# Kernel tuning notes

Measured on AMD Instinct MI355X. Metric: run time of the kernel, lower is better.

Reference implementation:

```python
"""Hybrid bidirectional encoder layer (Hymba-style parallel head groups) applied to two request groups with shared weights.

Inputs : x_prompt (BATCH, SEQ, D_MODEL), x_sample (DEC_BATCH, DEC_SEQ, D_MODEL), then all parameters.
Outputs: (y_prompt (BATCH, SEQ, D_MODEL), y_sample (DEC_BATCH, DEC_SEQ, D_MODEL)).

Per sequence: prepend 16 learned meta tokens, input LayerNorm, then DEPTH layers of
  h <- LN1(alpha*h + W_out[ SSD-group(h) ; MLA-group(h) ])   (one combined input projection)
  h <- LN2(alpha*h + PEER(h))
and drop the meta positions.
"""
import math
import jax, jax.numpy as jnp
from jax import lax

D_MODEL = 1024
BATCH = 8
SEQ = 2048
DEPTH = 1
DEC_BATCH = 16
DEC_SEQ = 2048

N_META = 16
SSM_HEADS = 16
SSM_HEAD_DIM = 64
D_SSM = SSM_HEADS * SSM_HEAD_DIM
SSM_GROUPS = 2
HEADS_PER_GROUP = SSM_HEADS // SSM_GROUPS
D_STATE = 128
D_CONV = 5
D_CONV_CH = D_SSM + 2 * SSM_GROUPS * D_STATE
CHUNK = 128
META_PAD = CHUNK - N_META
MLA_HEADS = 8
QK_NOPE_DIM = 64
QK_ROPE_DIM = 32
V_HEAD_DIM = 64
Q_LORA_RANK = 384
KV_LORA_RANK = 256
D_ATTN = MLA_HEADS * V_HEAD_DIM
ROPE_THETA = 10000.0
Q_BLOCK = 128
D_MIX = D_SSM + D_ATTN
SPLIT_Z = D_SSM
SPLIT_XBC = SPLIT_Z + D_CONV_CH
SPLIT_DT = SPLIT_XBC + 2 * SSM_HEADS
SPLIT_CQ = SPLIT_DT + Q_LORA_RANK
SPLIT_CKV = SPLIT_CQ + KV_LORA_RANK
D_IN_PROJ = SPLIT_CKV + QK_ROPE_DIM
PEER_HEADS = 8
N_KEYS = 128
N_EXPERTS = N_KEYS * N_KEYS
PEER_TOPK = 16
D_KEY = 256
D_SUBKEY = D_KEY // 2
PEER_BLOCK = 256
DEEPNORM_ALPHA = (2.0 * DEPTH) ** 0.25
DEEPNORM_BETA = (8.0 * DEPTH) ** -0.25
EPS = 1e-5


def layer_norm(x, g, b):
    xf = x.astype(jnp.float32)
    mu = jnp.mean(xf, -1, keepdims=True)
    var = jnp.mean(jnp.square(xf - mu), -1, keepdims=True)
    return ((xf - mu) * lax.rsqrt(var + EPS) * g.astype(jnp.float32) + b.astype(jnp.float32)).astype(x.dtype)


def rms_norm(x, g):
    xf = x.astype(jnp.float32)
    ms = jnp.mean(jnp.square(xf), -1, keepdims=True)
    return (xf * lax.rsqrt(ms + EPS) * g.astype(jnp.float32)).astype(x.dtype)


def depthwise_conv(x, w, bias):
    c = x.shape[-1]
    y = lax.conv_general_dilated(x, w[:, None, :].astype(x.dtype), window_strides=(1,),
                                 padding=[(D_CONV // 2, D_CONV // 2)],
                                 dimension_numbers=("NWC", "WIO", "NWC"), feature_group_count=c)
    return y + bias.astype(x.dtype)


def segsum(a):
    t = a.shape[-1]
    cs = jnp.cumsum(a, -1)
    d = cs[..., :, None] - cs[..., None, :]
    mask = jnp.tril(jnp.ones((t, t), dtype=bool))
    return jnp.where(mask, d, -jnp.inf)


def ssd_chunked(xdt, da, bm, cm):
    """Chunked state-space-duality scan (one direction, zero initial state).
    xdt (b, Lp, G, Hg, P) = dt * x;  da (b, Lp, G, Hg) = dt * A (float32);  bm, cm (b, Lp, G, N)."""
    b, lp = xdt.shape[:2]
    nc = lp // CHUNK
    x = xdt.reshape(b, nc, CHUNK, SSM_GROUPS, HEADS_PER_GROUP, SSM_HEAD_DIM)
    bc = bm.reshape(b, nc, CHUNK, SSM_GROUPS, D_STATE)
    cc = cm.reshape(b, nc, CHUNK, SSM_GROUPS, D_STATE)
    a = da.reshape(b, nc, CHUNK, SSM_GROUPS, HEADS_PER_GROUP).transpose(0, 3, 4, 1, 2)
    a_cs = jnp.cumsum(a, -1)
    lmat = jnp.exp(segsum(a))
    cb = jnp.einsum("bclgn,bcsgn->bcgls", cc, bc)
    y_diag = jnp.einsum("bcgls,bghcls,bcsghp->bclghp", cb, lmat, x)
    decay_states = jnp.exp(a_cs[..., -1:] - a_cs)
    states = jnp.einsum("bclgn,bghcl,bclghp->bcghpn", bc, decay_states, x)
    states = jnp.concatenate([jnp.zeros_like(states[:, :1]), states], axis=1)
    a_last = jnp.pad(a_cs[..., -1], ((0, 0), (0, 0), (0, 0), (1, 0)))
    chunk_decay = jnp.exp(segsum(a_last))
    new_states = jnp.einsum("bghzc,bcghpn->bzghpn", chunk_decay, states)
    prev_states = new_states[:, :-1]
    y_off = jnp.einsum("bclgn,bcghpn,bghcl->bclghp", cc, prev_states, jnp.exp(a_cs))
    return (y_diag + y_off).reshape(b, lp, SSM_GROUPS, HEADS_PER_GROUP, SSM_HEAD_DIM)


def rope_tables(pos):
    half = QK_ROPE_DIM // 2
    inv = ROPE_THETA ** (-jnp.arange(half, dtype=jnp.float32) / half)
    ang = pos[:, None] * inv[None, :]
    return jnp.cos(ang), jnp.sin(ang)


def apply_rope(x, cos, sin):
    x1, x2 = jnp.split(x, 2, axis=-1)
    return jnp.concatenate([x1 * cos - x2 * sin, x1 * sin + x2 * cos], -1).astype(x.dtype)


def block_attention(q_nope, q_rope, k_nope, k_rope, v):
    """Bidirectional MLA attention swept over 128-query blocks.
    q_nope (b,L,H,dn), q_rope (b,L,H,dr), k_nope (b,L,H,dn), k_rope (b,L,dr) shared, v (b,L,H,dv)."""
    b, l, h, _ = q_nope.shape
    nb = -(-l // Q_BLOCK)
    pad = nb * Q_BLOCK - l

    def to_blocks(t):
        t = jnp.pad(t, ((0, 0), (0, pad), (0, 0), (0, 0)))
        return t.reshape(b, nb, Q_BLOCK, h, t.shape[-1]).transpose(1, 0, 2, 3, 4)

    scale = 1.0 / math.sqrt(QK_NOPE_DIM + QK_ROPE_DIM)

    def one_block(qb):
        qn, qr = qb
        s = jnp.einsum("bqhd,bkhd->bhqk", qn, k_nope) + jnp.einsum("bqhr,bkr->bhqk", qr, k_rope)
        pr = jax.nn.softmax(s.astype(jnp.float32) * scale, axis=-1)
        return jnp.einsum("bhqk,bkhd->bqhd", pr.astype(v.dtype), v)

    o = lax.map(one_block, (to_blocks(q_nope), to_blocks(q_rope)))
    return o.transpose(1, 0, 2, 3, 4).reshape(b, nb * Q_BLOCK, h, V_HEAD_DIM)[:, :l]


def pad_front(t):
    return jnp.pad(t, [(0, 0), (META_PAD, 0)] + [(0, 0)] * (t.ndim - 2))


def hybrid_mixer(h, pos, p):
    """Parallel head groups: SSD group (16 heads) and MLA group (8 heads) from one combined projection."""
    b, l, _ = h.shape
    proj = h @ p["w_in"]
    z = proj[..., :SPLIT_Z]
    xbc = proj[..., SPLIT_Z:SPLIT_XBC]
    dt_raw = proj[..., SPLIT_XBC:SPLIT_DT].astype(jnp.float32)
    c_q = proj[..., SPLIT_DT:SPLIT_CQ]
    c_kv = proj[..., SPLIT_CQ:SPLIT_CKV]
    k_rope = proj[..., SPLIT_CKV:]

    xbc = jax.nn.silu(depthwise_conv(xbc, p["conv_w"], p["conv_b"]))
    xs = xbc[..., :D_SSM].reshape(b, l, SSM_GROUPS, HEADS_PER_GROUP, SSM_HEAD_DIM)
    bm = xbc[..., D_SSM:D_SSM + SSM_GROUPS * D_STATE].reshape(b, l, SSM_GROUPS, D_STATE)
    cm = xbc[..., D_SSM + SSM_GROUPS * D_STATE:].reshape(b, l, SSM_GROUPS, D_STATE)
    gh = (SSM_GROUPS, HEADS_PER_GROUP)
    dt_f = jax.nn.softplus(dt_raw[..., :SSM_HEADS] + p["dt_bias_fwd"].astype(jnp.float32)).reshape(b, l, *gh)
    dt_b = jax.nn.softplus(dt_raw[..., SSM_HEADS:] + p["dt_bias_bwd"].astype(jnp.float32)).reshape(b, l, *gh)
    a_f = -jnp.exp(p["a_log_fwd"].astype(jnp.float32)).reshape(gh)
    a_b = -jnp.exp(p["a_log_bwd"].astype(jnp.float32)).reshape(gh)
    xs_p, bm_p, cm_p = pad_front(xs), pad_front(bm), pad_front(cm)
    dt_f_p, dt_b_p = pad_front(dt_f), pad_front(dt_b)
    y_f = ssd_chunked(xs_p * dt_f_p[..., None], dt_f_p * a_f, bm_p, cm_p)
    flip = lambda t: jnp.flip(t, axis=1)
    y_b = flip(ssd_chunked(flip(xs_p * dt_b_p[..., None]), flip(dt_b_p * a_b), flip(bm_p), flip(cm_p)))
    y = (y_f + y_b)[:, META_PAD:] + p["d_skip"].astype(jnp.float32).reshape(*gh, 1) * xs
    y = y.reshape(b, l, D_SSM).astype(h.dtype)
    y_ssm = rms_norm(y * jax.nn.silu(z), p["ssm_norm_g"])

    q = (rms_norm(c_q, p["q_norm_g"]) @ p["w_uq"]).reshape(b, l, MLA_HEADS, QK_NOPE_DIM + QK_ROPE_DIM)
    kv = (rms_norm(c_kv, p["kv_norm_g"]) @ p["w_ukv"]).reshape(b, l, MLA_HEADS, QK_NOPE_DIM + V_HEAD_DIM)
    cos, sin = rope_tables(pos)
    q_nope = q[..., :QK_NOPE_DIM]
    q_rope = apply_rope(q[..., QK_NOPE_DIM:], cos[:, None, :], sin[:, None, :])
    k_nope = kv[..., :QK_NOPE_DIM]
    v = kv[..., QK_NOPE_DIM:]
    k_rope = apply_rope(k_rope, cos, sin)
    o = block_attention(q_nope, q_rope, k_nope, k_rope, v).reshape(b, l, D_ATTN)
    y_attn = rms_norm(o.astype(h.dtype), p["attn_norm_g"])

    return jnp.concatenate([y_ssm, y_attn], axis=-1) @ p["w_out"]


def peer_ffn(h, p):
    """Product-key retrieval of single-neuron experts, 8 heads, top-16 per head."""
    b, l, d = h.shape
    t = b * l
    nblk = -(-t // PEER_BLOCK)
    xt = jnp.pad(h.reshape(t, d), ((0, nblk * PEER_BLOCK - t), (0, 0))).reshape(nblk, PEER_BLOCK, d)
    w_q, sub_keys, u_tab, v_tab = p["peer_w_query"], p["peer_sub_keys"], p["peer_u"], p["peer_v"]

    def block(xb):
        q = (xb @ w_q).reshape(PEER_BLOCK, PEER_HEADS, 2, D_SUBKEY)
        s1 = jnp.einsum("thd,hnd->thn", q[:, :, 0], sub_keys[0]).astype(jnp.float32)
        s2 = jnp.einsum("thd,hnd->thn", q[:, :, 1], sub_keys[1]).astype(jnp.float32)
        v1, i1 = lax.top_k(s1, PEER_TOPK)
        v2, i2 = lax.top_k(s2, PEER_TOPK)
        cand = (v1[..., :, None] + v2[..., None, :]).reshape(PEER_BLOCK, PEER_HEADS, PEER_TOPK * PEER_TOPK)
        cidx = (i1[..., :, None] * N_KEYS + i2[..., None, :]).reshape(PEER_BLOCK, PEER_HEADS, PEER_TOPK * PEER_TOPK)
        top_s, sel = lax.top_k(cand, PEER_TOPK)
        experts = jnp.take_along_axis(cidx, sel, axis=-1)
        g = jax.nn.softmax(top_s, axis=-1)
        u = jnp.take(u_tab, experts, axis=0)
        act = jax.nn.gelu(jnp.einsum("thkd,td->thk", u, xb).astype(jnp.float32), approximate=False)
        ve = jnp.take(v_tab, experts, axis=0)
        return jnp.einsum("thk,thkd->td", (g * act).astype(ve.dtype), ve)

    out = lax.map(block, xt).reshape(nblk * PEER_BLOCK, d)[:t]
    return out.reshape(b, l, d).astype(h.dtype)


def encode(x, meta_tokens, ln_in_g, ln_in_b, layer_params):
    b, s, _ = x.shape
    meta = jnp.broadcast_to(meta_tokens.astype(x.dtype)[None], (b, N_META, D_MODEL))
    h = layer_norm(jnp.concatenate([meta, x], axis=1), ln_in_g, ln_in_b)
    pos = jnp.arange(s + N_META, dtype=jnp.float32)
    for li in range(DEPTH):
        p = {k: w[li] for k, w in layer_params.items()}
        h = layer_norm(DEEPNORM_ALPHA * h + hybrid_mixer(h, pos, p), p["ln1_g"], p["ln1_b"])
        h = layer_norm(DEEPNORM_ALPHA * h + peer_ffn(h, p), p["ln2_g"], p["ln2_b"])
    return h[:, N_META:]


def setup_inputs(seed: int = 0) -> dict:
    key = jax.random.key(seed)
    ks = jax.random.split(key, 32)
    nrm = lambda k, shape, s: jax.random.normal(k, shape, jnp.float32) * s
    gain = lambda k, n: 1.0 + 0.02 * jax.random.normal(k, (DEPTH, n), jnp.float32)
    bias = lambda k, n: 0.02 * jax.random.normal(k, (DEPTH, n), jnp.float32)

    def dt_bias(k):
        dt = jnp.exp(jax.random.uniform(k, (DEPTH, SSM_HEADS), jnp.float32, math.log(1e-3), math.log(1e-1)))
        return dt + jnp.log(-jnp.expm1(-dt))

    return {
        "x_prompt": jax.random.normal(ks[0], (BATCH, SEQ, D_MODEL), jnp.float32),
        "x_sample": jax.random.normal(ks[1], (DEC_BATCH, DEC_SEQ, D_MODEL), jnp.float32),
        "meta_tokens": nrm(ks[2], (N_META, D_MODEL), 1.0),
        "ln_in_g": 1.0 + 0.02 * jax.random.normal(ks[3], (D_MODEL,), jnp.float32),
        "ln_in_b": 0.02 * jax.random.normal(ks[4], (D_MODEL,), jnp.float32),
        "w_in": nrm(ks[5], (DEPTH, D_MODEL, D_IN_PROJ), D_MODEL ** -0.5),
        "conv_w": nrm(ks[6], (DEPTH, D_CONV, D_CONV_CH), D_CONV ** -0.5),
        "conv_b": bias(ks[7], D_CONV_CH),
        "dt_bias_fwd": dt_bias(ks[8]),
        "dt_bias_bwd": dt_bias(ks[9]),
        "a_log_fwd": jnp.log(jax.random.uniform(ks[10], (DEPTH, SSM_HEADS), jnp.float32, 1.0, 16.0)),
        "a_log_bwd": jnp.log(jax.random.uniform(ks[11], (DEPTH, SSM_HEADS), jnp.float32, 1.0, 16.0)),
        "d_skip": gain(ks[12], SSM_HEADS),
        "ssm_norm_g": gain(ks[13], D_SSM),
        "q_norm_g": gain(ks[14], Q_LORA_RANK),
        "w_uq": nrm(ks[15], (DEPTH, Q_LORA_RANK, MLA_HEADS * (QK_NOPE_DIM + QK_ROPE_DIM)), Q_LORA_RANK ** -0.5),
        "kv_norm_g": gain(ks[16], KV_LORA_RANK),
        "w_ukv": nrm(ks[17], (DEPTH, KV_LORA_RANK, MLA_HEADS * (QK_NOPE_DIM + V_HEAD_DIM)), KV_LORA_RANK ** -0.5),
        "attn_norm_g": gain(ks[18], D_ATTN),
        "w_out": nrm(ks[19], (DEPTH, D_MIX, D_MODEL), DEEPNORM_BETA * D_MIX ** -0.5),
        "ln1_g": gain(ks[20], D_MODEL),
        "ln1_b": bias(ks[21], D_MODEL),
        "peer_w_query": nrm(ks[22], (DEPTH, D_MODEL, PEER_HEADS * D_KEY), D_MODEL ** -0.5),
        "peer_sub_keys": nrm(ks[23], (DEPTH, 2, PEER_HEADS, N_KEYS, D_SUBKEY), D_SUBKEY ** -0.5),
        "peer_u": nrm(ks[24], (DEPTH, N_EXPERTS, D_MODEL), D_MODEL ** -0.5),
        "peer_v": nrm(ks[25], (DEPTH, N_EXPERTS, D_MODEL), DEEPNORM_BETA * PEER_HEADS ** -0.5),
        "ln2_g": gain(ks[26], D_MODEL),
        "ln2_b": bias(ks[27], D_MODEL),
    }


def reference(x_prompt, x_sample, meta_tokens, ln_in_g, ln_in_b, w_in, conv_w, conv_b,
              dt_bias_fwd, dt_bias_bwd, a_log_fwd, a_log_bwd, d_skip, ssm_norm_g,
              q_norm_g, w_uq, kv_norm_g, w_ukv, attn_norm_g, w_out, ln1_g, ln1_b,
              peer_w_query, peer_sub_keys, peer_u, peer_v, ln2_g, ln2_b):
    layer_params = dict(w_in=w_in, conv_w=conv_w, conv_b=conv_b, dt_bias_fwd=dt_bias_fwd,
                        dt_bias_bwd=dt_bias_bwd, a_log_fwd=a_log_fwd, a_log_bwd=a_log_bwd,
                        d_skip=d_skip, ssm_norm_g=ssm_norm_g, q_norm_g=q_norm_g, w_uq=w_uq,
                        kv_norm_g=kv_norm_g, w_ukv=w_ukv, attn_norm_g=attn_norm_g, w_out=w_out,
                        ln1_g=ln1_g, ln1_b=ln1_b, peer_w_query=peer_w_query,
                        peer_sub_keys=peer_sub_keys, peer_u=peer_u, peer_v=peer_v,
                        ln2_g=ln2_g, ln2_b=ln2_b)
    y_prompt = encode(x_prompt, meta_tokens, ln_in_g, ln_in_b, layer_params)
    y_sample = encode(x_sample, meta_tokens, ln_in_g, ln_in_b, layer_params)
    return (y_prompt, y_sample)
```

## Files before the change

### kernel.hip

```cpp
#include <hip/hip_runtime.h>
#include <hip/hip_cooperative_groups.h>
#include <cstdio>
#include <cstdint>
namespace cg = cooperative_groups;

typedef unsigned short bf16_t;
typedef short bf16x8 __attribute__((ext_vector_type(8)));
typedef float f32x4 __attribute__((ext_vector_type(4)));
typedef float f32x16 __attribute__((ext_vector_type(16)));
typedef unsigned u32x4 __attribute__((ext_vector_type(4)));
typedef unsigned u32x2 __attribute__((ext_vector_type(2)));

#define NTHREADS 512
#define LAS __attribute__((address_space(3)))
constexpr int DM = 1024;
constexpr int NSEQ = 24, SEQ = 2048, NMETA = 16, LSEQ = 2064;
constexpr int TX = NSEQ * SEQ;
constexpr int TM = TX + NMETA;
constexpr int TP = 49408;
constexpr int LP = 2176, NCH = 17, MPAD = 112;
constexpr int DINP = 3328;
constexpr float EPS = 1e-5f;
constexpr float ALPHA = 1.189207115002721f;
constexpr size_t LDS_BYTES = 160 * 1024;

struct Params {
  const float *x_prompt, *x_sample, *meta, *ln_in_g, *ln_in_b, *w_in, *conv_w, *conv_b,
      *dt_bias_f, *dt_bias_b, *a_log_f, *a_log_b, *d_skip, *ssm_norm_g, *q_norm_g, *w_uq, *kv_norm_g, *w_ukv,
      *attn_norm_g, *w_out, *ln1_g, *ln1_b, *peer_wq, *peer_sk, *peer_u, *peer_v, *ln2_g, *ln2_b;
  float* out;
  bf16_t *h0, *WinT, *WuqT, *WkT, *WvT, *WoutT, *WpT, *z, *xbc_raw, *rest, *cqn, *ckvn, *kr;
  float *dtv, *Pv, *Atot;
  bf16_t *XT, *Cm, *Bm, *BmT;
  bf16_t *q, *Kb, *vT, *o, *Y, *Yb2, *ycat, *h1;
  unsigned char *Uq, *Vq;
  unsigned char* h1q;
  float *su, *sv, *sx;
  bf16_t* pd;
  bf16_t* pre2;
  unsigned char* cq;
  float* csc;
  unsigned* bar;
  bf16_t* pre;
  unsigned short* experts;
  float* gates;
};

__device__ __forceinline__ int phase_tid() { int t = threadIdx.x; asm volatile("" : "+v"(t)); return t; }
__device__ __forceinline__ void lds_barrier() {
  asm volatile("s_waitcnt lgkmcnt(0)" ::: "memory");
  __builtin_amdgcn_s_barrier();
  asm volatile("" ::: "memory");
}
__device__ __forceinline__ float bf2f(bf16_t v) { return __uint_as_float(((unsigned)v) << 16); }
__device__ __forceinline__ float bflo(unsigned v) { return __uint_as_float(v << 16); }
__device__ __forceinline__ float bfhi(unsigned v) { return __uint_as_float(v & 0xffff0000u); }
typedef __bf16 bf16x2_t __attribute__((ext_vector_type(2)));
typedef float f32x2_t __attribute__((ext_vector_type(2)));
__device__ __forceinline__ unsigned pk_bf16(float lo, float hi) {
  f32x2_t f = {lo, hi};
  bf16x2_t b = __builtin_convertvector(f, bf16x2_t);
  return __builtin_bit_cast(unsigned, b);
}
__device__ __forceinline__ bf16_t f2bf(float f) { return (bf16_t)(pk_bf16(f, 0.f) & 0xffffu); }
__device__ __forceinline__ float wave_sum(float v) {
#pragma unroll
  for (int o = 32; o >= 1; o >>= 1) v += __shfl_xor(v, o);
  return v;
}
__device__ __forceinline__ void fast_sincos(float ang, float& sn, float& cs) {
  const float r = __builtin_amdgcn_fractf(ang * 0.15915494309189535f);
  sn = __builtin_amdgcn_sinf(r); cs = __builtin_amdgcn_cosf(r);
}
__device__ __forceinline__ float silu_f(float x) { return x * __builtin_amdgcn_rcpf(1.f + __expf(-x)); }
__device__ __forceinline__ int row_of(int seq, int pos) { return pos < NMETA ? TX + pos : seq * SEQ + pos - NMETA; }
__device__ __forceinline__ bf16x8 as_bf16x8(u32x4 v) { return __builtin_bit_cast(bf16x8, v); }

__device__ void transpose_convert(const float* in, bf16_t* out, int R, int C, int CP, char* smem) {
  float* tile = (float*)smem;
  const int tr = (R + 63) / 64, tc = (CP + 63) / 64;
  for (int t = blockIdx.x; t < tr * tc; t += gridDim.x) {
    const int r0 = (t / tc) * 64, c0 = (t % tc) * 64;
    __syncthreads();
    for (int i = phase_tid(); i < 4096; i += NTHREADS) {
      int r = i >> 6, c = i & 63;
      float v = 0.f;
      if (r0 + r < R && c0 + c < C) v = in[(size_t)(r0 + r) * C + c0 + c];
      tile[r * 65 + c] = v;
    }
    __syncthreads();
    for (int i = phase_tid(); i < 4096; i += NTHREADS) {
      int c = i >> 6, r = i & 63;
      if (r0 + r < R && c0 + c < CP) out[(size_t)(c0 + c) * R + r0 + r] = f2bf(tile[r * 65 + c]);
    }
  }
}

__device__ void fold_peer(const Params& p, char* smem) {
  float* wq_s = (float*)smem;
  float* sk_s = wq_s + 32 * 128;
  for (int item = blockIdx.x; item < 16 * 32; item += gridDim.x) {
    const int hj2 = item >> 5, k0 = (item & 31) * 32;
    const int h = hj2 >> 1, j = hj2 & 1;
    const float* skp = p.peer_sk + (size_t)(j * 8 + h) * 128 * 128;
    __syncthreads();
    for (int i = phase_tid(); i < 32 * 128; i += NTHREADS) {
      int k = i >> 7, d = i & 127;
      wq_s[i] = p.peer_wq[(size_t)(k0 + k) * 2048 + hj2 * 128 + d];
    }
    for (int i = phase_tid(); i < 128 * 128; i += NTHREADS) {
      int n = i >> 7, d = i & 127;
      sk_s[n * 129 + d] = skp[i];
    }
    __syncthreads();
    const int n = phase_tid() & 127, kq = phase_tid() >> 7;
    float acc[8];
#pragma unroll
    for (int i = 0; i < 8; ++i) acc[i] = 0.f;
    for (int d = 0; d < 128; ++d) {
      float s = sk_s[n * 129 + d];
#pragma unroll
      for (int i = 0; i < 8; ++i) acc[i] += wq_s[(kq * 8 + i) * 128 + d] * s;
    }
    u32x4 v;
    v[0] = pk_bf16(acc[0], acc[1]); v[1] = pk_bf16(acc[2], acc[3]);
    v[2] = pk_bf16(acc[4], acc[5]); v[3] = pk_bf16(acc[6], acc[7]);
    *(u32x4*)(p.WpT + (size_t)(hj2 * 128 + n) * 1024 + k0 + kq * 8) = v;
  }
}

__device__ void ln_in_phase(const Params& p) {
  const int lane = phase_tid() & 63, wid = phase_tid() >> 6;
  const int stride = gridDim.x * 8;
  auto src_of = [&](int row) -> const float* {
    return row < 8 * SEQ ? p.x_prompt + (size_t)row * DM : row < TX ? p.x_sample + (size_t)(row - 8 * SEQ) * DM : p.meta + (size_t)(row - TX) * DM;
  };
  int row = blockIdx.x * 8 + wid;
  f32x4 nx[4];
  if (row < TM) { const float* sp = src_of(row);
#pragma unroll
    for (int c = 0; c < 4; ++c) nx[c] = *(const f32x4*)(sp + c * 256 + lane * 4); }
  for (; row < TP; row += stride) {
    bf16_t* dst = p.h0 + (size_t)row * DM;
    if (row >= TM) {
      u32x4 zv = {0u, 0u, 0u, 0u};
      *(u32x4*)(dst + lane * 8) = zv; *(u32x4*)(dst + 512 + lane * 8) = zv;
      continue;
    }
    float v[16];
#pragma unroll
    for (int c = 0; c < 4; ++c)
#pragma unroll
      for (int j = 0; j < 4; ++j) v[c * 4 + j] = nx[c][j];
    if (row + stride < TM) { const float* sp = src_of(row + stride);
#pragma unroll
      for (int c = 0; c < 4; ++c) nx[c] = *(const f32x4*)(sp + c * 256 + lane * 4); }
    float s = 0.f;
#pragma unroll
    for (int j = 0; j < 16; ++j) s += v[j];
    const float mu = wave_sum(s) * (1.f / DM);
    float s2 = 0.f;
#pragma unroll
    for (int j = 0; j < 16; ++j) { float d = v[j] - mu; s2 += d * d; }
    const float rstd = rsqrtf(wave_sum(s2) * (1.f / DM) + EPS);
#pragma unroll
    for (int c = 0; c < 4; ++c) {
      const f32x4 g = *(const f32x4*)(p.ln_in_g + c * 256 + lane * 4), bb = *(const f32x4*)(p.ln_in_b + c * 256 + lane * 4);
      float o[4];
#pragma unroll
      for (int j = 0; j < 4; ++j) o[j] = (v[c * 4 + j] - mu) * rstd * g[j] + bb[j];
      *(u32x2*)(dst + c * 256 + lane * 4) = (u32x2){pk_bf16(o[0], o[1]), pk_bf16(o[2], o[3])};
    }
  }
}

__device__ __forceinline__ u32x4 pack8(const float (&v)[8]) {
  u32x4 w;
  w[0] = pk_bf16(v[0], v[1]); w[1] = pk_bf16(v[2], v[3]); w[2] = pk_bf16(v[4], v[5]); w[3] = pk_bf16(v[6], v[7]);
  return w;
}
__device__ __forceinline__ unsigned fkey(float f) {
  unsigned u = __float_as_uint(f);
  return u ^ (((unsigned)((int)u >> 31)) | 0x80000000u);
}
__device__ __forceinline__ float keyf(unsigned k) {
  unsigned u = (k & 0x80000000u) ? (k ^ 0x80000000u) : ~k;
  return __uint_as_float(u);
}
__device__ __forceinline__ void sort16_desc(unsigned (&v)[16]) {
  { unsigned _h = max(v[0], v[13]); v[13] = min(v[0], v[13]); v[0] = _h; }
  { unsigned _h = max(v[1], v[12]); v[12] = min(v[1], v[12]); v[1] = _h; }
  { unsigned _h = max(v[2], v[15]); v[15] = min(v[2], v[15]); v[2] = _h; }
  { unsigned _h = max(v[3], v[14]); v[14] = min(v[3], v[14]); v[3] = _h; }
  { unsigned _h = max(v[4], v[8]); v[8] = min(v[4], v[8]); v[4] = _h; }
  { unsigned _h = max(v[5], v[6]); v[6] = min(v[5], v[6]); v[5] = _h; }
  { unsigned _h = max(v[7], v[11]); v[11] = min(v[7], v[11]); v[7] = _h; }
  { unsigned _h = max(v[9], v[10]); v[10] = min(v[9], v[10]); v[9] = _h; }
  { unsigned _h = max(v[0], v[5]); v[5] = min(v[0], v[5]); v[0] = _h; }
  { unsigned _h = max(v[1], v[7]); v[7] = min(v[1], v[7]); v[1] = _h; }
  { unsigned _h = max(v[2], v[9]); v[9] = min(v[2], v[9]); v[2] = _h; }
  { unsigned _h = max(v[3], v[4]); v[4] = min(v[3], v[4]); v[3] = _h; }
  { unsigned _h = max(v[6], v[13]); v[13] = min(v[6], v[13]); v[6] = _h; }
  { unsigned _h = max(v[8], v[14]); v[14] = min(v[8], v[14]); v[8] = _h; }
  { unsigned _h = max(v[10], v[15]); v[15] = min(v[10], v[15]); v[10] = _h; }
  { unsigned _h = max(v[11], v[12]); v[12] = min(v[11], v[12]); v[11] = _h; }
  { unsigned _h = max(v[0], v[1]); v[1] = min(v[0], v[1]); v[0] = _h; }
  { unsigned _h = max(v[2], v[3]); v[3] = min(v[2], v[3]); v[2] = _h; }
  { unsigned _h = max(v[4], v[5]); v[5] = min(v[4], v[5]); v[4] = _h; }
  { unsigned _h = max(v[6], v[8]); v[8] = min(v[6], v[8]); v[6] = _h; }
  { unsigned _h = max(v[7], v[9]); v[9] = min(v[7], v[9]); v[7] = _h; }
  { unsigned _h = max(v[10], v[11]); v[11] = min(v[10], v[11]); v[10] = _h; }
  { unsigned _h = max(v[12], v[13]); v[13] = min(v[12], v[13]); v[12] = _h; }
  { unsigned _h = max(v[14], v[15]); v[15] = min(v[14], v[15]); v[14] = _h; }
  { unsigned _h = max(v[0], v[2]); v[2] = min(v[0], v[2]); v[0] = _h; }
  { unsigned _h = max(v[1], v[3]); v[3] = min(v[1], v[3]); v[1] = _h; }
  { unsigned _h = max(v[4], v[10]); v[10] = min(v[4], v[10]); v[4] = _h; }
  { unsigned _h = max(v[5], v[11]); v[11] = min(v[5], v[11]); v[5] = _h; }
  { unsigned _h = max(v[6], v[7]); v[7] = min(v[6], v[7]); v[6] = _h; }
  { unsigned _h = max(v[8], v[9]); v[9] = min(v[8], v[9]); v[8] = _h; }
  { unsigned _h = max(v[12], v[14]); v[14] = min(v[12], v[14]); v[12] = _h; }
  { unsigned _h = max(v[13], v[15]); v[15] = min(v[13], v[15]); v[13] = _h; }
  { unsigned _h = max(v[1], v[2]); v[2] = min(v[1], v[2]); v[1] = _h; }
  { unsigned _h = max(v[3], v[12]); v[12] = min(v[3], v[12]); v[3] = _h; }
  { unsigned _h = max(v[4], v[6]); v[6] = min(v[4], v[6]); v[4] = _h; }
  { unsigned _h = max(v[5], v[7]); v[7] = min(v[5], v[7]); v[5] = _h; }
  { unsigned _h = max(v[8], v[10]); v[10] = min(v[8], v[10]); v[8] = _h; }
  { unsigned _h = max(v[9], v[11]); v[11] = min(v[9], v[11]); v[9] = _h; }
  { unsigned _h = max(v[13], v[14]); v[14] = min(v[13], v[14]); v[13] = _h; }
  { unsigned _h = max(v[1], v[4]); v[4] = min(v[1], v[4]); v[1] = _h; }
  { unsigned _h = max(v[2], v[6]); v[6] = min(v[2], v[6]); v[2] = _h; }
  { unsigned _h = max(v[5], v[8]); v[8] = min(v[5], v[8]); v[5] = _h; }
  { unsigned _h = max(v[7], v[10]); v[10] = min(v[7], v[10]); v[7] = _h; }
  { unsigned _h = max(v[9], v[13]); v[13] = min(v[9], v[13]); v[9] = _h; }
  { unsigned _h = max(v[11], v[14]); v[14] = min(v[11], v[14]); v[11] = _h; }
  { unsigned _h = max(v[2], v[4]); v[4] = min(v[2], v[4]); v[2] = _h; }
  { unsigned _h = max(v[3], v[6]); v[6] = min(v[3], v[6]); v[3] = _h; }
  { unsigned _h = max(v[9], v[12]); v[12] = min(v[9], v[12]); v[9] = _h; }
  { unsigned _h = max(v[11], v[13]); v[13] = min(v[11], v[13]); v[11] = _h; }
  { unsigned _h = max(v[3], v[5]); v[5] = min(v[3], v[5]); v[3] = _h; }
  { unsigned _h = max(v[6], v[8]); v[8] = min(v[6], v[8]); v[6] = _h; }
  { unsigned _h = max(v[7], v[9]); v[9] = min(v[7], v[9]); v[7] = _h; }
  { unsigned _h = max(v[10], v[12]); v[12] = min(v[10], v[12]); v[10] = _h; }
  { unsigned _h = max(v[3], v[4]); v[4] = min(v[3], v[4]); v[3] = _h; }
  { unsigned _h = max(v[5], v[6]); v[6] = min(v[5], v[6]); v[5] = _h; }
  { unsigned _h = max(v[7], v[8]); v[8] = min(v[7], v[8]); v[7] = _h; }
  { unsigned _h = max(v[9], v[10]); v[10] = min(v[9], v[10]); v[9] = _h; }
  { unsigned _h = max(v[11], v[12]); v[12] = min(v[11], v[12]); v[11] = _h; }
  { unsigned _h = max(v[6], v[7]); v[7] = min(v[6], v[7]); v[6] = _h; }
  { unsigned _h = max(v[8], v[9]); v[9] = min(v[8], v[9]); v[8] = _h; }
}
__device__ __forceinline__ void merge16_desc(unsigned (&v)[16], const unsigned (&o)[16]) {
  v[0] = max(v[0], o[15]);
  v[1] = max(v[1], o[14]);
  v[2] = max(v[2], o[13]);
  v[3] = max(v[3], o[12]);
  v[4] = max(v[4], o[11]);
  v[5] = max(v[5], o[10]);
  v[6] = max(v[6], o[9]);
  v[7] = max(v[7], o[8]);
  v[8] = max(v[8], o[7]);
  v[9] = max(v[9], o[6]);
  v[10] = max(v[10], o[5]);
  v[11] = max(v[11], o[4]);
  v[12] = max(v[12], o[3]);
  v[13] = max(v[13], o[2]);
  v[14] = max(v[14], o[1]);
  v[15] = max(v[15], o[0]);
  { unsigned _h = max(v[0], v[8]); v[8] = min(v[0], v[8]); v[0] = _h; }
  { unsigned _h = max(v[1], v[9]); v[9] = min(v[1], v[9]); v[1] = _h; }
  { unsigned _h = max(v[2], v[10]); v[10] = min(v[2], v[10]); v[2] = _h; }
  { unsigned _h = max(v[3], v[11]); v[11] = min(v[3], v[11]); v[3] = _h; }
  { unsigned _h = max(v[4], v[12]); v[12] = min(v[4], v[12]); v[4] = _h; }
  { unsigned _h = max(v[5], v[13]); v[13] = min(v[5], v[13]); v[5] = _h; }
  { unsigned _h = max(v[6], v[14]); v[14] = min(v[6], v[14]); v[6] = _h; }
  { unsigned _h = max(v[7], v[15]); v[15] = min(v[7], v[15]); v[7] = _h; }
  { unsigned _h = max(v[0], v[4]); v[4] = min(v[0], v[4]); v[0] = _h; }
  { unsigned _h = max(v[1], v[5]); v[5] = min(v[1], v[5]); v[1] = _h; }
  { unsigned _h = max(v[2], v[6]); v[6] = min(v[2], v[6]); v[2] = _h; }
  { unsigned _h = max(v[3], v[7]); v[7] = min(v[3], v[7]); v[3] = _h; }
  { unsigned _h = max(v[8], v[12]); v[12] = min(v[8], v[12]); v[8] = _h; }
  { unsigned _h = max(v[9], v[13]); v[13] = min(v[9], v[13]); v[9] = _h; }
  { unsigned _h = max(v[10], v[14]); v[14] = min(v[10], v[14]); v[10] = _h; }
  { unsigned _h = max(v[11], v[15]); v[15] = min(v[11], v[15]); v[11] = _h; }
  { unsigned _h = max(v[0], v[2]); v[2] = min(v[0], v[2]); v[0] = _h; }
  { unsigned _h = max(v[1], v[3]); v[3] = min(v[1], v[3]); v[1] = _h; }
  { unsigned _h = max(v[4], v[6]); v[6] = min(v[4], v[6]); v[4] = _h; }
  { unsigned _h = max(v[5], v[7]); v[7] = min(v[5], v[7]); v[5] = _h; }
  { unsigned _h = max(v[8], v[10]); v[10] = min(v[8], v[10]); v[8] = _h; }
  { unsigned _h = max(v[9], v[11]); v[11] = min(v[9], v[11]); v[9] = _h; }
  { unsigned _h = max(v[12], v[14]); v[14] = min(v[12], v[14]); v[12] = _h; }
  { unsigned _h = max(v[13], v[15]); v[15] = min(v[13], v[15]); v[13] = _h; }
  { unsigned _h = max(v[0], v[1]); v[1] = min(v[0], v[1]); v[0] = _h; }
  { unsigned _h = max(v[2], v[3]); v[3] = min(v[2], v[3]); v[2] = _h; }
  { unsigned _h = max(v[4], v[5]); v[5] = min(v[4], v[5]); v[4] = _h; }
  { unsigned _h = max(v[6], v[7]); v[7] = min(v[6], v[7]); v[6] = _h; }
  { unsigned _h = max(v[8], v[9]); v[9] = min(v[8], v[9]); v[8] = _h; }
  { unsigned _h = max(v[10], v[11]); v[11] = min(v[10], v[11]); v[10] = _h; }
  { unsigned _h = max(v[12], v[13]); v[13] = min(v[12], v[13]); v[12] = _h; }
  { unsigned _h = max(v[14], v[15]); v[15] = min(v[14], v[15]); v[14] = _h; }
}
#define TOPK_INSERT_FROM(V, X, J0) { _Pragma("unroll") for (int _j = (J0); _j < 16; ++_j) { unsigned _hi = max(V[_j], X); X = min(V[_j], X); V[_j] = _hi; } }
#define TOPK_INSERT(V, X) { _Pragma("unroll") for (int _j = 0; _j < 16; ++_j) { unsigned _hi = max(V[_j], X); X = min(V[_j], X); V[_j] = _hi; } }

namespace pg8 {
constexpr int BM = 256, BK = 64, HALF = 128, HTB = HALF * BK * 2, STAGE_BYTES = 8 * HTB, NXCD = 8, WGM = 8;
__device__ __forceinline__ int lds_byte(int r, int c) { const int st = (r >> 4) * 2 + (c >> 5), rr = r & 15, cc = c & 31, ob = rr * 64 + cc * 2; return st * 1024 + (ob ^ (((ob >> 9) & 1) << 5)); }
__device__ __forceinline__ void stage_rc(int b, int& R, int& C) { const int st = b / 1024, sb = b % 1024, swz = sb ^ (((sb >> 9) & 1) << 5); R = (st >> 1) * 16 + swz / 64; C = (st & 1) * 32 + (swz % 64) / 2; }
__device__ __forceinline__ int perm32(int rho) { const int n = rho >> 4, i = rho & 15; return 8 * (i >> 2) + 4 * n + (i & 3); }
struct Unit { int pm, pn; };
struct Gemm { const bf16_t* A; const bf16_t* Bt; int M, N, K; };
struct StaticOrder {
  int nM, nN, nwg, G, c;
  __device__ void init(int M, int N, int G_, int c_) { nM = M / BM; nN = N / BM; nwg = nM * nN; G = G_; c = c_; }
  __device__ bool next(int i, Unit& u) const {
    const long L = (long)i * G + c; if (L >= nwg) return false;
    int wgid = (int)L; { const int q = nwg / NXCD, r = nwg % NXCD, xcd = wgid % NXCD, off = wgid / NXCD; wgid = (xcd < r ? xcd * (q + 1) : r * (q + 1) + (xcd - r) * q) + off; }
    const int nig = WGM * nN, gid = wgid / nig, fm = gid * WGM, gsz = (nM - fm) < WGM ? (nM - fm) : WGM;
    u.pm = fm + ((wgid % nig) % gsz); u.pn = (wgid % nig) / gsz; return true;
  }
  __device__ __forceinline__ void a_ready(const Unit&) const {}
  __device__ __forceinline__ void done(const Unit&) const {}
};
template <class Epi, class Sched>
__device__ __forceinline__ void gemm_phase(LAS unsigned char* lds, const Gemm g, const Sched& S, const Epi& E) {
  const int tid = phase_tid(), wid = __builtin_amdgcn_readfirstlane(tid >> 6), lane = tid & 63, wr = wid >> 2, wc = wid & 3, fr = lane & 15, fq = lane >> 4;
  const int K = g.K, nt = K / BK;
  unsigned voffA[2], voffB[2];
#pragma unroll
  for (int i = 0; i < 2; ++i) { int R, C; stage_rc(tid * 16 + i * 8192, R, C); const int Rb = Epi::PERM ? ((R & ~31) + perm32(R & 31)) : R;
    voffA[i] = (unsigned)(R * K + C) * 2u; voffB[i] = (unsigned)(Rb * K + C) * 2u; }
  const size_t kstep = (size_t)(BK * 2);
  const size_t hstep = (size_t)HALF * K * 2;
  const size_t tstep = 2 * hstep;
  const unsigned ldsw = (unsigned)wid * 1024u;
  const int aoff = lds_byte(wr * 64 + fr, fq * 8), boff = lds_byte(wc * 32 + fr, fq * 8);
#define PG8_SA(b, h) (((b) * 2 + (h)) * HTB)
#define PG8_SB(b, h) ((4 + (b) * 2 + (h)) * HTB)
#define PG8_STAGE(bufoff, gbase, voff) do { _Pragma("unroll") for (int _i = 0; _i < 2; ++_i) \
    __builtin_amdgcn_global_load_lds((const unsigned*)((const char*)(gbase) + (voff)[_i]), (LAS unsigned*)(lds + (bufoff) + ldsw + _i * 8192), 16, 0, 0); } while (0)
#define PG8_LDA(dst, b, h) do { _Pragma("unroll") for (int m = 0; m < 4; ++m) _Pragma("unroll") for (int k = 0; k < 2; ++k) dst[m][k] = *(const LAS bf16x8*)(lds + PG8_SA(b, h) + aoff + m * 2048 + k * 1024); } while (0)
#define PG8_LDB(dst, b, h) do { _Pragma("unroll") for (int n = 0; n < 2; ++n) _Pragma("unroll") for (int k = 0; k < 2; ++k) dst[n][k] = *(const LAS bf16x8*)(lds + PG8_SB(b, h) + boff + n * 2048 + k * 1024); } while (0)
#define PG8_MMA(ai, bj, At, Bt) do { __builtin_amdgcn_s_setprio(1); _Pragma("unroll") for (int m = 0; m < 4; ++m) _Pragma("unroll") for (int n = 0; n < 2; ++n) _Pragma("unroll") for (int k = 0; k < 2; ++k) \
    acc[ai][bj][m][n] = __builtin_amdgcn_mfma_f32_16x16x32_bf16(Bt[n][k], At[m][k], acc[ai][bj][m][n], 0, 0, 0); __builtin_amdgcn_s_setprio(0); } while (0)
#define PG8_WAIT_V(n) asm volatile("s_waitcnt vmcnt(" #n ")" ::: "memory")
#define PG8_WAIT_L(n) asm volatile("s_waitcnt lgkmcnt(" #n ")" ::: "memory")
#define PG8_BAR __builtin_amdgcn_s_barrier()
#define PG8_SCHED __builtin_amdgcn_sched_barrier(0)
  Unit cur, nxt; int ui = 0;
  if (!S.next(0, cur)) return;
  f32x4 acc[2][2][4][2];
#pragma unroll
  for (int a = 0; a < 2; ++a)
#pragma unroll
    for (int b = 0; b < 2; ++b)
#pragma unroll
      for (int m = 0; m < 4; ++m)
#pragma unroll
        for (int n = 0; n < 2; ++n) acc[a][b][m][n] = (f32x4){0.f, 0.f, 0.f, 0.f};
  bf16x8 At[4][2], B0[2][2], B1[2][2];
  const char* cA = (const char*)g.A + (size_t)cur.pm * tstep; const char* cB = (const char*)g.Bt + (size_t)cur.pn * tstep;
  S.a_ready(cur);
  PG8_STAGE(PG8_SB(0, 0), cB, voffB); PG8_STAGE(PG8_SA(0, 0), cA, voffA); PG8_STAGE(PG8_SB(0, 1), cB + hstep, voffB); PG8_STAGE(PG8_SA(0, 1), cA + hstep, voffA);
  if (wr == 1) PG8_BAR;
  PG8_WAIT_V(4); PG8_BAR;
  PG8_STAGE(PG8_SB(1, 0), cB + kstep, voffB); PG8_STAGE(PG8_SA(1, 0), cA + kstep, voffA); PG8_STAGE(PG8_SB(1, 1), cB + hstep + kstep, voffB);
  PG8_WAIT_V(6); PG8_BAR;
  for (;;) {
    const bool has_next = S.next(ui + 1, nxt);
    const char* nA = has_next ? (const char*)g.A + (size_t)nxt.pm * tstep : cA; const char* nB = has_next ? (const char*)g.Bt + (size_t)nxt.pn * tstep : cB;
    for (int t = 0; t < nt; t += 2) {
      const bool last = (t == nt - 2);
      const char* a1 = cA + (size_t)(t + 1) * kstep;
      const char* a2 = last ? nA : cA + (size_t)(t + 2) * kstep; const char* b2 = last ? nB : cB + (size_t)(t + 2) * kstep;
      const char* a3 = a2 + kstep; const char* b3 = b2 + kstep;
      if (last && has_next) S.a_ready(nxt);
      PG8_LDB(B0, 0, 0); PG8_SCHED; PG8_LDA(At, 0, 0); PG8_STAGE(PG8_SA(1, 1), a1 + hstep, voffA);
      PG8_WAIT_L(8); PG8_BAR; PG8_WAIT_L(0); PG8_MMA(0, 0, At, B0); PG8_BAR; PG8_SCHED;
      PG8_LDB(B1, 0, 1); PG8_STAGE(PG8_SB(0, 0), b2, voffB);
      PG8_BAR; PG8_WAIT_L(0); PG8_MMA(0, 1, At, B1); PG8_BAR;
      PG8_LDA(At, 0, 1); PG8_STAGE(PG8_SA(0, 0), a2, voffA);
      PG8_BAR; PG8_WAIT_L(0); PG8_MMA(1, 0, At, B0); PG8_BAR; PG8_SCHED;
      PG8_STAGE(PG8_SB(0, 1), b2 + hstep, voffB);
      PG8_WAIT_V(6); PG8_BAR; PG8_MMA(1, 1, At, B1); PG8_BAR;
      PG8_LDB(B0, 1, 0); PG8_SCHED; PG8_LDA(At, 1, 0); PG8_STAGE(PG8_SA(0, 1), a2 + hstep, voffA);
      PG8_WAIT_L(8); PG8_BAR; PG8_WAIT_L(0); PG8_MMA(0, 0, At, B0); PG8_BAR; PG8_SCHED;
      PG8_LDB(B1, 1, 1); PG8_STAGE(PG8_SB(1, 0), b3, voffB);
      PG8_BAR; PG8_WAIT_L(0); PG8_MMA(0, 1, At, B1); PG8_BAR;
      PG8_LDA(At, 1, 1); PG8_STAGE(PG8_SA(1, 0), a3, voffA);
      PG8_BAR; PG8_WAIT_L(0); PG8_MMA(1, 0, At, B0); PG8_BAR; PG8_SCHED;
      PG8_STAGE(PG8_SB(1, 1), b3 + hstep, voffB);
      PG8_WAIT_V(6); PG8_BAR; PG8_MMA(1, 1, At, B1); PG8_BAR;
    }
    if constexpr (!Epi::AFTER_DRAIN) { E(acc, cur, wr, wc, fr, fq); S.done(cur); }
    if (!has_next) break;
#pragma unroll
    for (int a = 0; a < 2; ++a)
#pragma unroll
      for (int b = 0; b < 2; ++b)
#pragma unroll
        for (int m = 0; m < 4; ++m)
#pragma unroll
          for (int n = 0; n < 2; ++n) acc[a][b][m][n] = (f32x4){0.f, 0.f, 0.f, 0.f};
    cur = nxt; cA = nA; cB = nB; ++ui;
  }
  PG8_WAIT_V(0);
  if (wr == 0) PG8_BAR;
  PG8_BAR;
  if constexpr (Epi::AFTER_DRAIN) { E.fused(acc, cur, wr, wc, fr, fq, (char*)lds); S.done(cur); }
#undef PG8_SA
#undef PG8_SB
#undef PG8_STAGE
#undef PG8_LDA
#undef PG8_LDB
#undef PG8_MMA
#undef PG8_WAIT_V
#undef PG8_WAIT_L
#undef PG8_BAR
#undef PG8_SCHED
}
struct EpiBf16S {
  static constexpr bool PERM = true, AFTER_DRAIN = false;
  bf16_t* d0; int ld0; int c0; bf16_t* d1; int ld1; int c1; bf16_t* d2; int ld2;
  __device__ __forceinline__ void operator()(const f32x4 (&acc)[2][2][4][2], const Unit& u, int wr, int wc, int fr, int fq) const {
    const int colt = u.pn * BM;
    bf16_t* base; int ld;
    if (colt < c0) { base = d0 + colt; ld = ld0; } else if (colt < c1) { base = d1 + (colt - c0); ld = ld1; } else { base = d2 + (colt - c1); ld = ld2; }
    const int L = fq * 16 + fr;
    const int srcl = ((L & 3) * 16 + (L >> 2)) * 4;
    const int row0 = u.pm * BM + wr * 64 + (L >> 2), col0 = wc * 32 + 8 * (L & 3);
#pragma unroll
    for (int ai = 0; ai < 2; ++ai)
#pragma unroll
      for (int m = 0; m < 4; ++m) {
        bf16_t* rowp = base + (size_t)(row0 + ai * HALF + m * 16) * ld + col0;
#pragma unroll
        for (int bj = 0; bj < 2; ++bj) {
          const f32x4 v0 = acc[ai][bj][m][0], v1 = acc[ai][bj][m][1];
          u32x4 w; w[0] = pk_bf16(v0[0], v0[1]); w[1] = pk_bf16(v0[2], v0[3]); w[2] = pk_bf16(v1[0], v1[1]); w[3] = pk_bf16(v1[2], v1[3]);
          u32x4 x;
#pragma unroll
          for (int k = 0; k < 4; ++k) x[k] = (unsigned)__builtin_amdgcn_ds_bpermute(srcl, (int)w[k]);
          *(u32x4*)(rowp + bj * HALF) = x;
        }
      }
  }
};
struct EpiOutRes {
  static constexpr bool PERM = true, AFTER_DRAIN = false;
  bf16_t* pre; const bf16_t* h0;
  __device__ __forceinline__ void operator()(const f32x4 (&acc)[2][2][4][2], const Unit& u, int wr, int wc, int fr, int fq) const {
    const int row0 = u.pm * BM + wr * 64 + fr, col0 = u.pn * BM + wc * 32 + 8 * fq;
#pragma unroll
    for (int ai = 0; ai < 2; ++ai)
#pragma unroll
      for (int m = 0; m < 4; ++m) {
        const size_t off = (size_t)(row0 + ai * HALF + m * 16) * 1024 + col0;
#pragma unroll
        for (int bj = 0; bj < 2; ++bj) {
          const size_t o = off + bj * HALF;
          const u32x4 h = *(const u32x4*)(h0 + o);
          const f32x4 v0 = acc[ai][bj][m][0], v1 = acc[ai][bj][m][1];
          u32x4 w;
          w[0] = pk_bf16(v0[0] + ALPHA * bflo(h[0]), v0[1] + ALPHA * bfhi(h[0]));
          w[1] = pk_bf16(v0[2] + ALPHA * bflo(h[1]), v0[3] + ALPHA * bfhi(h[1]));
          w[2] = pk_bf16(v1[0] + ALPHA * bflo(h[2]), v1[1] + ALPHA * bfhi(h[2]));
          w[3] = pk_bf16(v1[2] + ALPHA * bflo(h[3]), v1[3] + ALPHA * bfhi(h[3]));
          *(u32x4*)(pre + o) = w;
        }
      }
  }
};
struct OneUnit {
  Unit u;
  __device__ bool next(int i, Unit& o) const { if (i) return false; o = u; return true; }
  __device__ __forceinline__ void a_ready(const Unit&) const {}
  __device__ __forceinline__ void done(const Unit&) const {}
};
struct EpiPeerScore {
  static constexpr bool PERM = false, AFTER_DRAIN = true;
  unsigned short* experts; float* gates;
  static constexpr int LDC = 260;
  __device__ void fused(const f32x4 (&acc)[2][2][4][2], const Unit& u, int wr, int wc, int fr, int fq, char* smem) const {
    float* Ct = (float*)smem;
    unsigned char* ibase = (unsigned char*)smem + 128 * LDC * 4;
    const int tid = phase_tid();
    const int row = tid >> 2, j = (tid >> 1) & 1, half = tid & 1;
#pragma unroll
    for (int ai = 0; ai < 2; ++ai) {
#pragma unroll
      for (int bj = 0; bj < 2; ++bj)
#pragma unroll
        for (int m = 0; m < 4; ++m)
#pragma unroll
          for (int n = 0; n < 2; ++n)
            *(f32x4*)(Ct + (wr * 64 + m * 16 + fr) * LDC + bj * 128 + wc * 32 + n * 16 + 4 * fq) = acc[ai][bj][m][n];
      lds_barrier();
      unsigned v[16];
      const float* rowp = Ct + row * LDC + j * 128 + half * 64;
#pragma unroll
      for (int grp = 0; grp < 4; ++grp) {
        unsigned o[16];
#pragma unroll
        for (int c4 = 0; c4 < 4; ++c4) {
          f32x4 sv = *(const f32x4*)(rowp + grp * 16 + c4 * 4);
#pragma unroll
          for (int k = 0; k < 4; ++k) o[c4 * 4 + k] = (fkey(sv[k]) & ~127u) | (unsigned)(127 - (half * 64 + grp * 16 + c4 * 4 + k));
        }
        sort16_desc(o);
        if (grp == 0) {
#pragma unroll
          for (int k = 0; k < 16; ++k) v[k] = o[k];
        } else merge16_desc(v, o);
      }
      {
        unsigned o[16];
#pragma unroll
        for (int k = 0; k < 16; ++k) o[k] = __shfl_xor(v[k], 1);
        merge16_desc(v, o);
      }
      unsigned w[16];
#pragma unroll
      for (int k = 0; k < 16; ++k) w[k] = __shfl_xor(v[k], 2);
      unsigned v0[16], v1[16];
#pragma unroll
      for (int k = 0; k < 16; ++k) { unsigned a0 = v[k], b0 = w[k]; asm volatile("" : "+v"(a0), "+v"(b0)); v0[k] = j ? b0 : a0; v1[k] = j ? a0 : b0; }
      unsigned char* ib = ibase + row * 32;
      if ((tid & 3) == 0) {
#pragma unroll
        for (int q4 = 0; q4 < 4; ++q4) {
          unsigned x0 = 0u, x1 = 0u;
#pragma unroll
          for (int k = 0; k < 4; ++k) { x0 |= (127u - (v0[q4 * 4 + k] & 127u)) << (8 * k); x1 |= (127u - (v1[q4 * 4 + k] & 127u)) << (8 * k); }
          ((unsigned*)ib)[q4] = x0; ((unsigned*)ib)[4 + q4] = x1;
        }
      }
      float f1[16], f2[16];
#pragma unroll
      for (int k = 0; k < 16; ++k) { f1[k] = keyf(v0[k] & ~127u); f2[k] = keyf(v1[k] & ~127u); }
      unsigned c[16];
      {
        const int qd_ = tid & 3;
        const bool q1 = qd_ == 1, q2 = qd_ == 2, q3 = qd_ == 3;
        { const float xa = f1[0], xb = (q3 ? f2[3] : (q2 ? f2[2] : (q1 ? f2[1] : f2[0]))); const unsigned tg = (q3 ? 252u : (q2 ? 253u : (q1 ? 254u : 255u))); c[0] = (fkey(xa + xb) & ~255u) | tg; }
        { const float xa = f1[0], xb = (q3 ? f2[7] : (q2 ? f2[6] : (q1 ? f2[5] : f2[4]))); const unsigned tg = (q3 ? 248u : (q2 ? 249u : (q1 ? 250u : 251u))); c[1] = (fkey(xa + xb) & ~255u) | tg; }
        { const float xa = f1[0], xb = (q3 ? f2[11] : (q2 ? f2[10] : (q1 ? f2[9] : f2[8]))); const unsigned tg = (q3 ? 244u : (q2 ? 245u : (q1 ? 246u : 247u))); c[2] = (fkey(xa + xb) & ~255u) | tg; }
        { const float xa = f1[0], xb = (q3 ? f2[15] : (q2 ? f2[14] : (q1 ? f2[13] : f2[12]))); const unsigned tg = (q3 ? 240u : (q2 ? 241u : (q1 ? 242u : 243u))); c[3] = (fkey(xa + xb) & ~255u) | tg; }
        { const float xa = f1[1], xb = (q3 ? f2[3] : (q2 ? f2[2] : (q1 ? f2[1] : f2[0]))); const unsigned tg = (q3 ? 236u : (q2 ? 237u : (q1 ? 238u : 239u))); c[4] = (fkey(xa + xb) & ~255u) | tg; }
        { const float xa = f1[1], xb = (q3 ? f2[7] : (q2 ? f2[6] : (q1 ? f2[5] : f2[4]))); const unsigned tg = (q3 ? 232u : (q2 ? 233u : (q1 ? 234u : 235u))); c[5] = (fkey(xa + xb) & ~255u) | tg; }
        { const float xa = f1[2], xb = (q3 ? f2[3] : (q2 ? f2[2] : (q1 ? f2[1] : f2[0]))); const unsigned tg = (q3 ? 220u : (q2 ? 221u : (q1 ? 222u : 223u))); c[6] = (fkey(xa + xb) & ~255u) | tg; }
        { const float xa = (q3 ? f1[3] : (q2 ? f1[3] : (q1 ? f1[3] : f1[2]))), xb = (q3 ? f2[2] : (q2 ? f2[1] : (q1 ? f2[0] : f2[4]))); const unsigned tg = (q3 ? 205u : (q2 ? 206u : (q1 ? 207u : 219u))); c[7] = (fkey(xa + xb) & ~255u) | tg; }
        { const float xa = (q3 ? f1[4] : (q2 ? f1[4] : (q1 ? f1[4] : f1[3]))), xb = (q3 ? f2[2] : (q2 ? f2[1] : (q1 ? f2[0] : f2[3]))); const unsigned tg = (q3 ? 189u : (q2 ? 190u : (q1 ? 191u : 204u))); c[8] = (fkey(xa + xb) & ~255u) | tg; }
        { const float xa = (q3 ? f1[6] : (q2 ? f1[6] : f1[5])), xb = (q3 ? f2[1] : (q2 ? f2[0] : (q1 ? f2[1] : f2[0]))); const unsigned tg = (q3 ? 158u : (q2 ? 159u : (q1 ? 174u : 175u))); c[9] = (fkey(xa + xb) & ~255u) | tg; }
        { const float xa = (q3 ? f1[9] : (q2 ? f1[8] : f1[7])), xb = (q3 ? f2[0] : (q2 ? f2[0] : (q1 ? f2[1] : f2[0]))); const unsigned tg = (q3 ? 111u : (q2 ? 127u : (q1 ? 142u : 143u))); c[10] = (fkey(xa + xb) & ~255u) | tg; }
        { const float xa = (q3 ? f1[13] : (q2 ? f1[12] : (q1 ? f1[11] : f1[10]))), xb = f2[0]; const unsigned tg = (q3 ? 47u : (q2 ? 63u : (q1 ? 79u : 95u))); c[11] = (fkey(xa + xb) & ~255u) | tg; }
        { const float xa = (q3 ? -3.0e38f : (q2 ? -3.0e38f : (q1 ? f1[15] : f1[14]))), xb = (q3 ? 0.f : (q2 ? 0.f : f2[0])); const unsigned tg = (q3 ? 0u : (q2 ? 0u : (q1 ? 15u : 31u))); c[12] = (fkey(xa + xb) & ~255u) | tg; }
        c[13] = 0u; c[14] = 0u; c[15] = 0u;
        sort16_desc(c);
        unsigned o[16];
#pragma unroll
        for (int k = 0; k < 16; ++k) o[k] = __shfl_xor(c[k], 1);
        merge16_desc(c, o);
#pragma unroll
        for (int k = 0; k < 16; ++k) o[k] = __shfl_xor(c[k], 2);
        merge16_desc(c, o);
      }
      float e[16];
      const float mx = keyf(c[0] & ~255u);
      float sum = 0.f;
#pragma unroll
      for (int k = 0; k < 16; ++k) { e[k] = __expf(keyf(c[k] & ~255u) - mx); sum += e[k]; }
      const float inv = 1.f / sum;
      asm volatile("s_waitcnt lgkmcnt(0)" ::: "memory");
      const int qd = tid & 3;
      const size_t idx = ((size_t)(u.pm * BM + ai * HALF + row) * 8 + u.pn) * 16 + qd * 4;
      unsigned ew[2]; float gt[4];
#pragma unroll
      for (int k = 0; k < 4; ++k) {
        unsigned k0 = c[k], k1 = c[4 + k], k2 = c[8 + k], k3 = c[12 + k]; float e0 = e[k], e1 = e[4 + k], e2 = e[8 + k], e3 = e[12 + k];
        asm volatile("" : "+v"(k0), "+v"(k1), "+v"(k2), "+v"(k3), "+v"(e0), "+v"(e1), "+v"(e2), "+v"(e3));
        const unsigned key = qd == 0 ? k0 : qd == 1 ? k1 : qd == 2 ? k2 : k3;
        const float ev = qd == 0 ? e0 : qd == 1 ? e1 : qd == 2 ? e2 : e3;
        const unsigned ab = 255u - (key & 255u);
        const unsigned ex = (unsigned)ib[ab >> 4] * 128u + (unsigned)ib[16 + (ab & 15)];
        if (k & 1) ew[k >> 1] |= ex << 16; else ew[k >> 1] = ex;
        gt[k] = ev * inv;
      }
      *(u32x2*)(experts + idx) = (u32x2){ew[0], ew[1]};
      *(f32x4*)(gates + idx) = (f32x4){gt[0], gt[1], gt[2], gt[3]};
      lds_barrier();
    }
  }
};
template <class Epi>
__device__ __forceinline__ void run_drained(char* smem, const bf16_t* A, const bf16_t* Bt, int M, int N, int K, const Epi& E) {
  StaticOrder S; S.init(M, N, gridDim.x, blockIdx.x);
  for (int i = 0;; ++i) {
    Unit u; if (!S.next(i, u)) break;
    gemm_phase((LAS unsigned char*)smem, Gemm{A, Bt, M, N, K}, OneUnit{u}, E);
  }
}
template <class Epi>
__device__ __forceinline__ void run(char* smem, const bf16_t* A, const bf16_t* Bt, int M, int N, int K, const Epi& E) {
  StaticOrder S; S.init(M, N, gridDim.x, blockIdx.x);
  gemm_phase((LAS unsigned char*)smem, Gemm{A, Bt, M, N, K}, S, E);
}
}

__device__ void conv_phase(const Params& p, char* smem) {
  bf16_t* raw = (bf16_t*)smem;
  const int tid = phase_tid();
  u32x4 rr_[3];
  auto gload = [&](int item) {
    const int cb = item % 24, c = (item / 24) % NCH, seq = item / (24 * NCH);
#pragma unroll
    for (int j = 0; j < 3; ++j) {
      const int i = tid + j * NTHREADS;
      const int rr = i >> 3, k8 = i & 7;
      const int pos = c * 128 - 2 + rr - MPAD;
      u32x4 v = {0u, 0u, 0u, 0u};
      if (i < 132 * 8 && pos >= 0 && pos < LSEQ) v = *(const u32x4*)(p.xbc_raw + (size_t)row_of(seq, pos) * 1536 + cb * 64 + k8 * 8);
      rr_[j] = v;
    }
  };
  if ((int)blockIdx.x < NSEQ * NCH * 24) gload(blockIdx.x);
  for (int item = blockIdx.x; item < NSEQ * NCH * 24; item += gridDim.x) {
    const int cb = item % 24, c = (item / 24) % NCH, seq = item / (24 * NCH);
    __syncthreads();
#pragma unroll
    for (int j = 0; j < 3; ++j) {
      const int i = tid + j * NTHREADS;
      if (i < 132 * 8) *(u32x4*)(raw + (i >> 3) * 64 + (i & 7) * 8) = rr_[j];
    }
    __syncthreads();
    if (item + (int)gridDim.x < NSEQ * NCH * 24) gload(item + gridDim.x);
    const int ch = tid & 63, l0 = (tid >> 6) * 16;
    const int gch = cb * 64 + ch;
    float w[5];
#pragma unroll
    for (int k = 0; k < 5; ++k) w[k] = p.conv_w[k * 1536 + gch];
    const float bias = p.conv_b[gch];
    float win[20];
#pragma unroll
    for (int i = 0; i < 20; ++i) win[i] = bf2f(raw[(l0 + i) * 64 + ch]);
    float o[16];
#pragma unroll
    for (int i = 0; i < 16; ++i) {
      float a = bias;
#pragma unroll
      for (int k = 0; k < 5; ++k) a += w[k] * win[i + k];
      int pos = c * 128 + l0 + i - MPAD;
      o[i] = (pos >= 0 && pos < LSEQ) ? silu_f(a) : 0.f;
    }
    u32x4 lo, hi;
    lo[0] = pk_bf16(o[0], o[1]); lo[1] = pk_bf16(o[2], o[3]); lo[2] = pk_bf16(o[4], o[5]); lo[3] = pk_bf16(o[6], o[7]);
    hi[0] = pk_bf16(o[8], o[9]); hi[1] = pk_bf16(o[10], o[11]); hi[2] = pk_bf16(o[12], o[13]); hi[3] = pk_bf16(o[14], o[15]);
    if (cb < 16) {
      bf16_t* d = p.XT + ((((size_t)seq * NCH + c) * 16 + cb) * 64 + ch) * 128 + l0;
      *(u32x4*)d = lo; *(u32x4*)(d + 8) = hi;
    } else if (cb < 20) {
      const int g = (cb - 16) >> 1, n = ((cb - 16) & 1) * 64 + ch;
      bf16_t* d = p.BmT + ((((size_t)seq * NCH + c) * 2 + g) * 128 + n) * 128 + l0;
      *(u32x4*)d = lo; *(u32x4*)(d + 8) = hi;
      bf16_t* d2 = p.Bm + ((size_t)seq * LP + c * 128 + l0) * 256 + g * 128 + n;
#pragma unroll
      for (int i = 0; i < 16; ++i) d2[(size_t)i * 256] = f2bf(o[i]);
    } else {
      const int g = (cb - 20) >> 1, n = ((cb - 20) & 1) * 64 + ch;
      bf16_t* d2 = p.Cm + ((size_t)seq * LP + c * 128 + l0) * 256 + g * 128 + n;
#pragma unroll
      for (int i = 0; i < 16; ++i) d2[(size_t)i * 256] = f2bf(o[i]);
    }
  }
}

__device__ void token_phase(const Params& p) {
  const int lane = phase_tid() & 63, wid = phase_tid() >> 6;
  for (int row = blockIdx.x * 8 + wid; row < TP; row += gridDim.x * 8) {
    if (row >= TM) {
      unsigned* dq = (unsigned*)(p.cqn + (size_t)row * 384) + lane * 3;
      dq[0] = 0u; dq[1] = 0u; dq[2] = 0u;
      *(u32x2*)(p.ckvn + (size_t)row * 256 + lane * 4) = (u32x2){0u, 0u};
      continue;
    }
    const bf16_t* src = p.rest + (size_t)row * 768;
    {
      const unsigned* s = (const unsigned*)(src + 32) + lane * 3;
      unsigned a0 = s[0], a1 = s[1], a2 = s[2];
      float v[6] = {bflo(a0), bfhi(a0), bflo(a1), bfhi(a1), bflo(a2), bfhi(a2)};
      float ss = 0.f;
#pragma unroll
      for (int j = 0; j < 6; ++j) ss += v[j] * v[j];
      const float r = rsqrtf(wave_sum(ss) * (1.f / 384.f) + EPS);
      const float* g = p.q_norm_g + lane * 6;
      unsigned* d = (unsigned*)(p.cqn + (size_t)row * 384) + lane * 3;
      d[0] = pk_bf16(v[0] * r * g[0], v[1] * r * g[1]);
      d[1] = pk_bf16(v[2] * r * g[2], v[3] * r * g[3]);
      d[2] = pk_bf16(v[4] * r * g[4], v[5] * r * g[5]);
    }
    {
      u32x2 a = *(const u32x2*)(src + 416 + lane * 4);
      float v[4] = {bflo(a[0]), bfhi(a[0]), bflo(a[1]), bfhi(a[1])};
      float ss = v[0] * v[0] + v[1] * v[1] + v[2] * v[2] + v[3] * v[3];
      const float r = rsqrtf(wave_sum(ss) * (1.f / 256.f) + EPS);
      const float* g = p.kv_norm_g + lane * 4;
      u32x2 w;
      w[0] = pk_bf16(v[0] * r * g[0], v[1] * r * g[1]); w[1] = pk_bf16(v[2] * r * g[2], v[3] * r * g[3]);
      *(u32x2*)(p.ckvn + (size_t)row * 256 + lane * 4) = w;
    }
    if (lane < 16) {
      const float pos = (float)(row < TX ? NMETA + (row & (SEQ - 1)) : row - TX);
      const float inv = exp2f(-(float)lane * (13.287712379549449f / 16.f));
      const float ang = pos * inv;
      float sn, cs; fast_sincos(ang, sn, cs);
      const float x1 = bf2f(src[672 + lane]), x2 = bf2f(src[688 + lane]);
      p.kr[(size_t)row * 32 + lane] = f2bf(x1 * cs - x2 * sn);
      p.kr[(size_t)row * 32 + 16 + lane] = f2bf(x1 * sn + x2 * cs);
    }
  }
}

__device__ void dt_phase(const Params& p) {
  const int lane = phase_tid() & 63, wid = phase_tid() >> 6;
  for (int item = blockIdx.x * 8 + wid; item < NSEQ * 2 * NCH; item += gridDim.x * 8) {
    const int c = item % NCH, dir = (item / NCH) & 1, seq = item / (NCH * 2);
    u32x4 raw[2][2];
#pragma unroll
    for (int j = 0; j < 2; ++j) {
      const int pos = c * 128 + lane * 2 + j - MPAD;
      raw[j][0] = (u32x4){0u, 0u, 0u, 0u}; raw[j][1] = raw[j][0];
      if (pos >= 0) {
        const bf16_t* src = p.rest + (size_t)row_of(seq, pos) * 768 + dir * 16;
        raw[j][0] = *(const u32x4*)src; raw[j][1] = *(const u32x4*)(src + 8);
      }
    }
    const float* biasp = dir ? p.dt_bias_b : p.dt_bias_f;
    const float* alogp = dir ? p.a_log_b : p.a_log_f;
#pragma unroll
    for (int h = 0; h < 16; ++h) {
      const float bias = biasp[h];
      const float a = -__expf(alogp[h]);
      float dt[2], da[2];
#pragma unroll
      for (int j = 0; j < 2; ++j) {
        const int pos = c * 128 + lane * 2 + j - MPAD;
        const unsigned w = raw[j][h >> 3][(h >> 1) & 3];
        const float x = ((h & 1) ? bfhi(w) : bflo(w)) + bias;
        const float v = pos >= 0 ? (x > 20.f ? x : log1pf(__expf(x))) : 0.f;
        dt[j] = v; da[j] = v * a;
      }
      const float s2 = da[0] + da[1];
      float incl = s2;
#pragma unroll
      for (int o = 1; o < 64; o <<= 1) { float t = __shfl_up(incl, o); if (lane >= o) incl += t; }
      const float excl = incl - s2;
      const float tot = __shfl(incl, 63);
      const size_t base = ((size_t)(seq * 2 + dir) * 16 + h) * LP + c * 128 + lane * 2;
      float P0, P1;
      if (dir == 0) { P0 = excl + da[0]; P1 = incl; } else { P0 = -excl; P1 = -(excl + da[0]); }
      *(float2*)(p.dtv + base) = make_float2(dt[0], dt[1]);
      *(float2*)(p.Pv + base) = make_float2(P0, P1);
      if (lane == 0) p.Atot[((size_t)(seq * 2 + dir) * 16 + h) * NCH + c] = tot;
    }
  }
}

__device__ __forceinline__ void xcd_group_map(int b, int& gg, int& j) { const int r = b & 7, k = b >> 3; j = k & 7; gg = (k >> 3) * 8 + r; }
constexpr int KS_STRIDE = 208, VS_STRIDE = 136;
constexpr int ATT_STAGE = 64 * KS_STRIDE + 64 * VS_STRIDE;
static_assert(2 * ATT_STAGE <= 160 * 1024 - 64, "attn lds");
__device__ void attn_phase(const Params& p, char* smem) {
  const int tid = phase_tid(), lane = tid & 63, wid = tid >> 6;
  const int r32 = lane & 31, hh = lane >> 5;
  for (int item0 = blockIdx.x; item0 < NSEQ * 8 * 8; item0 += gridDim.x) {
    int item = item0;
    if (gridDim.x == 256) { int gg, j; xcd_group_map(blockIdx.x, gg, j); item = ((item0 >> 8) * 32 + gg) * 8 + j; }
    const int qb = item & 7, h = (item >> 3) & 7, seq = item >> 6;
    const float qscale = 0.10206207261596575f * 1.4426950408889634f;
    bf16x8 qf[6];
    {
      const int qi = qb * 256 + wid * 32 + r32;
      const bf16_t* qp = p.q + ((size_t)seq * SEQ + qi) * 768 + h * 96 + hh * 8;
      const float pos = (float)(NMETA + qi);
      u32x4 v[6];
#pragma unroll
      for (int i = 0; i < 6; ++i) v[i] = *(const u32x4*)(qp + i * 16);
#pragma unroll
      for (int i = 0; i < 4; ++i) {
        u32x4 w;
#pragma unroll
        for (int j = 0; j < 4; ++j) w[j] = pk_bf16(bflo(v[i][j]) * qscale, bfhi(v[i][j]) * qscale);
        qf[i] = as_bf16x8(w);
      }
      u32x4 w1, w2;
#pragma unroll
      for (int j = 0; j < 4; ++j) {
        float o1[2], o2[2];
#pragma unroll
        for (int e = 0; e < 2; ++e) {
          const int k = 8 * hh + 2 * j + e;
          const float x1 = e ? bfhi(v[4][j]) : bflo(v[4][j]), x2 = e ? bfhi(v[5][j]) : bflo(v[5][j]);
          const float inv = exp2f(-(float)k * (13.287712379549449f / 16.f));
          float sn, cs; fast_sincos(pos * inv, sn, cs);
          o1[e] = (x1 * cs - x2 * sn) * qscale; o2[e] = (x1 * sn + x2 * cs) * qscale;
        }
        w1[j] = pk_bf16(o1[0], o1[1]); w2[j] = pk_bf16(o2[0], o2[1]);
      }
      qf[4] = as_bf16x8(w1); qf[5] = as_bf16x8(w2);
    }
    f32x16 oacc[2], negm;
#pragma unroll
    for (int i = 0; i < 16; ++i) { oacc[0][i] = 0.f; oacc[1][i] = 0.f; negm[i] = 0.f; }
    float l_run = 0.f;

    u32x4 rk, rkr, rv;
    const bf16_t* vTb = p.vT + (size_t)(h * 64) * TP;
    auto gload = [&](int kt) {
      const u32x4 zero = {0u, 0u, 0u, 0u};
      if (kt < 32) {
        { int key = tid >> 3, ch = tid & 7;
          rk = *(const u32x4*)(p.Kb + ((size_t)seq * SEQ + kt * 64 + key) * 512 + h * 64 + ch * 8); }
        if (tid < 256) { int key = tid >> 2, ch = tid & 3;
          rkr = *(const u32x4*)(p.kr + ((size_t)seq * SEQ + kt * 64 + key) * 32 + ch * 8); }
        { int dv = tid >> 3, ch = tid & 7;
          rv = *(const u32x4*)(vTb + (size_t)dv * TP + seq * SEQ + kt * 64 + ch * 8); }
      } else {
        { int key = tid >> 3, ch = tid & 7;
          rk = key < 16 ? *(const u32x4*)(p.Kb + (size_t)(TX + key) * 512 + h * 64 + ch * 8) : zero; }
        if (tid < 256) { int key = tid >> 2, ch = tid & 3;
          rkr = key < 16 ? *(const u32x4*)(p.kr + (size_t)(TX + key) * 32 + ch * 8) : zero; }
        { int dv = tid >> 3, ch = tid & 7;
          rv = ch < 2 ? *(const u32x4*)(vTb + (size_t)dv * TP + TX + ch * 8) : zero; }
      }
    };
    auto sstore = [&](int st) {
      char* ks = smem + st * ATT_STAGE; char* vs = ks + 64 * KS_STRIDE;
      { int key = tid >> 3, ch = tid & 7; *(u32x4*)(ks + key * KS_STRIDE + ch * 16) = rk; }
      if (tid < 256) { int key = tid >> 2, ch = tid & 3; *(u32x4*)(ks + key * KS_STRIDE + 128 + ch * 16) = rkr; }
      { int dv = tid >> 3, ch = tid & 7; char* d = vs + dv * VS_STRIDE + ch * 16;
        *(u32x2*)d = (u32x2){rv[0], rv[1]}; *(u32x2*)(d + 8) = (u32x2){rv[2], rv[3]}; }
    };
    lds_barrier();
    gload(0); sstore(0);
    lds_barrier();
    for (int kt = 0; kt < 33; ++kt) {
      const int cur = kt & 1;
      if (kt + 1 < 33) gload(kt + 1);
      const char* ks_ = smem + cur * ATT_STAGE; const char* vs_ = ks_ + 64 * KS_STRIDE;
      f32x16 sacc[2];
      bf16x8 kfr[6][2];
#pragma unroll
      for (int ks = 0; ks < 6; ++ks)
#pragma unroll
        for (int t2 = 0; t2 < 2; ++t2) kfr[ks][t2] = *(const bf16x8*)(ks_ + (t2 * 32 + r32) * KS_STRIDE + ks * 32 + hh * 16);
      __builtin_amdgcn_sched_barrier(0);
#pragma unroll
      for (int ks = 0; ks < 6; ++ks)
#pragma unroll
        for (int t2 = 0; t2 < 2; ++t2)
          sacc[t2] = __builtin_amdgcn_mfma_f32_32x32x16_bf16(kfr[ks][t2], qf[ks], ks == 0 ? negm : sacc[t2], 0, 0, 0);
      __builtin_amdgcn_sched_barrier(0);
      u32x2 vfa[2][2][2], vfb[2][2][2];
#pragma unroll
      for (int t2 = 0; t2 < 2; ++t2)
#pragma unroll
        for (int s2 = 0; s2 < 2; ++s2)
#pragma unroll
          for (int dvt = 0; dvt < 2; ++dvt) {
            const char* vp = vs_ + (dvt * 32 + r32) * VS_STRIDE + (t2 * 32 + s2 * 16 + 4 * hh) * 2;
            vfa[t2][s2][dvt] = *(const u32x2*)vp; vfb[t2][s2][dvt] = *(const u32x2*)(vp + 16);
          }
      __builtin_amdgcn_sched_barrier(0);
      if (kt == 32) {
#pragma unroll
        for (int t2 = 0; t2 < 2; ++t2)
#pragma unroll
          for (int i = 0; i < 16; ++i) {
            int kk = t2 * 32 + (i & 3) + 8 * (i >> 2) + 4 * hh;
            if (kk >= 16) sacc[t2][i] = -1e30f;
          }
      }
      {
        float mx = sacc[0][0];
#pragma unroll
        for (int t2 = 0; t2 < 2; ++t2)
#pragma unroll
          for (int i = 0; i < 16; ++i) mx = fmaxf(mx, sacc[t2][i]);
        mx = fmaxf(mx, __shfl_xor(mx, 32));
        if (kt == 0 || __any(mx > 8.f)) {
          const float d = kt == 0 ? mx : fmaxf(mx, 0.f);
          const float alpha = kt == 0 ? 1.f : __builtin_amdgcn_exp2f(-d);
#pragma unroll
          for (int i = 0; i < 16; ++i) {
            sacc[0][i] -= d; sacc[1][i] -= d; negm[i] -= d;
            oacc[0][i] *= alpha; oacc[1][i] *= alpha;
          }
          l_run *= alpha;
        }
        float ps = 0.f;
#pragma unroll
        for (int t2 = 0; t2 < 2; ++t2)
#pragma unroll
          for (int i = 0; i < 16; ++i) { float e = __builtin_amdgcn_exp2f(sacc[t2][i]); sacc[t2][i] = e; ps += e; }
        l_run += ps;
      }
#pragma unroll
      for (int t2 = 0; t2 < 2; ++t2)
#pragma unroll
        for (int s2 = 0; s2 < 2; ++s2) {
          u32x4 pw;
#pragma unroll
          for (int j = 0; j < 4; ++j) pw[j] = pk_bf16(sacc[t2][s2 * 8 + 2 * j], sacc[t2][s2 * 8 + 2 * j + 1]);
          const bf16x8 pf = as_bf16x8(pw);
#pragma unroll
          for (int dvt = 0; dvt < 2; ++dvt) {
            const u32x2 a2 = vfa[t2][s2][dvt], b2 = vfb[t2][s2][dvt];
            bf16x8 vf = as_bf16x8((u32x4){a2[0], a2[1], b2[0], b2[1]});
            oacc[dvt] = __builtin_amdgcn_mfma_f32_32x32x16_bf16(vf, pf, oacc[dvt], 0, 0, 0);
          }
        }
      if (kt + 1 < 33) sstore(cur ^ 1);
      lds_barrier();
    }
    {
      const float l_tot = l_run + __shfl_xor(l_run, 32);
      const float inv = __builtin_amdgcn_rcpf(l_tot);
      const int qi = qb * 256 + wid * 32 + r32;
      bf16_t* op = p.o + ((size_t)seq * SEQ + qi) * 512 + h * 64;
#pragma unroll
      for (int dvt = 0; dvt < 2; ++dvt)
#pragma unroll
        for (int g4 = 0; g4 < 4; ++g4) {
          u32x2 w;
          w[0] = pk_bf16(oacc[dvt][g4 * 4 + 0] * inv, oacc[dvt][g4 * 4 + 1] * inv);
          w[1] = pk_bf16(oacc[dvt][g4 * 4 + 2] * inv, oacc[dvt][g4 * 4 + 3] * inv);
          *(u32x2*)(op + dvt * 32 + g4 * 8 + hh * 4) = w;
        }
    }
  }
  lds_barrier();
}

constexpr int SS_ROW = 272;
constexpr int SS_XT = 264;

constexpr int DG_CC = 0, DG_BC = 128 * SS_ROW, DG_XT = 2 * 128 * SS_ROW, DG_AR = DG_XT + 2 * 64 * SS_XT, DG_BW = DG_AR + 2 * 2048, DG_LDS = DG_BW + 8 * 512;
static_assert(DG_LDS <= 150 * 1024, "diag lds");
__device__ void ssd_diag_phase(const Params& p, char* smem) {
  const int tid = phase_tid(), lane = tid & 63, wid = tid >> 6;
  const int r32 = lane & 31, hh = lane >> 5;
  const int pt = wid & 1, lt = wid >> 1;
  const int l = lt * 32 + r32;
  for (int item = blockIdx.x; item < NSEQ * 16 * 2; item += gridDim.x) {
    const int g = item & 1, c = 1 + ((item >> 1) & 15), seq = item >> 5;
    u32x4 rx[2]; float ra = 0.f;
    auto gload_head = [&](int h) {
      const bf16_t* xt = p.XT + (((size_t)seq * NCH + c) * 16 + h) * 64 * 128;
#pragma unroll
      for (int i = 0; i < 2; ++i) { int id = tid + i * 512; int r = id >> 4, k = id & 15;
        rx[i] = *(const u32x4*)(xt + (size_t)r * 128 + k * 8); }
      const int arr = tid >> 7, idx = tid & 127, dir = arr & 1;
      const float* src = (arr < 2 ? p.Pv : p.dtv) + ((size_t)(seq * 2 + dir) * 16 + h) * LP + c * 128 + idx;
      ra = *src;
    };
    auto sstore_head = [&](int buf) {
#pragma unroll
      for (int i = 0; i < 2; ++i) { int id = tid + i * 512; int r = id >> 4, k = id & 15;
        char* d = smem + DG_XT + buf * 64 * SS_XT + r * SS_XT + k * 16;
        *(u32x2*)d = (u32x2){rx[i][0], rx[i][1]}; *(u32x2*)(d + 8) = (u32x2){rx[i][2], rx[i][3]}; }
      ((float*)(smem + DG_AR + buf * 2048))[tid] = ra;
    };
    lds_barrier();
    {
      const bf16_t* cm = p.Cm + ((size_t)seq * LP + c * 128) * 256 + g * 128;
      const bf16_t* bm = p.Bm + ((size_t)seq * LP + c * 128) * 256 + g * 128;
      u32x4 rc[4], rb[4];
#pragma unroll
      for (int i = 0; i < 4; ++i) { int id = tid + i * 512; int r = id >> 4, k = id & 15;
        rc[i] = *(const u32x4*)(cm + (size_t)r * 256 + k * 8); rb[i] = *(const u32x4*)(bm + (size_t)r * 256 + k * 8); }
      gload_head(g * 8);
#pragma unroll
      for (int i = 0; i < 4; ++i) { int id = tid + i * 512; int r = id >> 4, k = id & 15;
        *(u32x4*)(smem + DG_CC + r * SS_ROW + k * 16) = rc[i]; *(u32x4*)(smem + DG_BC + r * SS_ROW + k * 16) = rb[i]; }
      sstore_head(0);
    }
    lds_barrier();
    f32x16 xacc[4];
#pragma unroll
    for (int st = 0; st < 4; ++st) {
#pragma unroll
      for (int i = 0; i < 16; ++i) xacc[st][i] = 0.f;
#pragma unroll
      for (int ks = 0; ks < 8; ++ks) {
        bf16x8 bfg = *(const bf16x8*)(smem + DG_BC + (st * 32 + r32) * SS_ROW + ks * 32 + hh * 16);
        bf16x8 cfk = *(const bf16x8*)(smem + DG_CC + l * SS_ROW + ks * 32 + hh * 16);
        xacc[st] = __builtin_amdgcn_mfma_f32_32x32x16_bf16(bfg, cfk, xacc[st], 0, 0, 0);
      }
    }
    for (int h8 = 0; h8 < 8; ++h8) {
      const int h = g * 8 + h8, buf = h8 & 1;
      if (h8 + 1 < 8) gload_head(h + 1);
      const char* xtb = smem + DG_XT + buf * 64 * SS_XT;
      const float* Pf = (const float*)(smem + DG_AR + buf * 2048);
      const float* Pb = Pf + 128; const float* Df = Pf + 256; const float* Db = Pf + 384;
      const float Pfl = Pf[l], Pbl = Pb[l];
      float* bw = (float*)(smem + DG_BW + wid * 512);
      const float PrefF = Pf[lt * 32], PrefB = Pb[lt * 32 + 31];
      const float af = __expf(Pfl - PrefF), ab = __expf(Pbl - PrefB);
#pragma unroll
      for (int r = 0; r < 2; ++r) {
        const int sx = lane + 64 * r;
        float bv = 0.f;
        if (sx < lt * 32) bv = Df[sx] * __expf(PrefF - Pf[sx]);
        else if (sx >= (lt + 1) * 32) bv = Db[sx] * __expf(PrefB - Pb[sx]);
        bw[sx] = bv;
      }
      asm volatile("s_waitcnt lgkmcnt(0)" ::: "memory");
      f32x16 yacc;
#pragma unroll
      for (int i = 0; i < 16; ++i) yacc[i] = 0.f;
#pragma unroll
      for (int st = 0; st < 4; ++st) {
        float m[16];
        if (st != lt) {
          const float a = st < lt ? af : ab;
#pragma unroll
          for (int i = 0; i < 16; ++i) { const int sx = st * 32 + (i & 3) + 8 * (i >> 2) + 4 * hh;
            m[i] = xacc[st][i] * (a * bw[sx]); }
        } else {
#pragma unroll
          for (int i = 0; i < 16; ++i) { const int sx = st * 32 + (i & 3) + 8 * (i >> 2) + 4 * hh;
            const float wf = Df[sx] * __expf(Pfl - Pf[sx]), wb = Db[sx] * __expf(Pbl - Pb[sx]);
            m[i] = xacc[st][i] * ((sx <= l ? wf : 0.f) + (sx >= l ? wb : 0.f)); }
        }
#pragma unroll
        for (int s2 = 0; s2 < 2; ++s2) {
          u32x4 pw;
#pragma unroll
          for (int j = 0; j < 4; ++j) pw[j] = pk_bf16(m[s2 * 8 + 2 * j], m[s2 * 8 + 2 * j + 1]);
          const char* xp = xtb + (pt * 32 + r32) * SS_XT + (st * 32 + s2 * 16 + 4 * hh) * 2;
          u32x2 a = *(const u32x2*)xp, b2 = *(const u32x2*)(xp + 16);
          bf16x8 xf = as_bf16x8((u32x4){a[0], a[1], b2[0], b2[1]});
          yacc = __builtin_amdgcn_mfma_f32_32x32x16_bf16(xf, as_bf16x8(pw), yacc, 0, 0, 0);
        }
      }
      const float dskip = p.d_skip[h];
      bf16_t* yp = p.Y + ((size_t)seq * SEQ + (c - 1) * 128 + l) * 1024 + h * 64 + pt * 32 + 4 * hh;
#pragma unroll
      for (int g4 = 0; g4 < 4; ++g4) {
        float v[4];
#pragma unroll
        for (int j = 0; j < 4; ++j) {
          const int pp = pt * 32 + g4 * 8 + 4 * hh + j;
          v[j] = yacc[g4 * 4 + j] + dskip * bf2f(*(const bf16_t*)(xtb + pp * SS_XT + l * 2));
        }
        u32x2 w; w[0] = pk_bf16(v[0], v[1]); w[1] = pk_bf16(v[2], v[3]);
        *(u32x2*)(yp + g4 * 8) = w;
      }
      if (h8 + 1 < 8) sstore_head(buf ^ 1);
      lds_barrier();
    }
  }
  lds_barrier();
}

constexpr int OFF_CC = 0, OFF_BT = 128 * SS_ROW, OFF_XT = 2 * 128 * SS_ROW;
constexpr int OFF_XW = OFF_XT + 64 * SS_XT, OFF_SB = OFF_XW + 64 * SS_ROW, OFF_P = OFF_SB + 64 * SS_ROW, OFF_DT = OFF_P + 512;
constexpr int OFF_AT = OFF_DT + 512;
constexpr int OFF_WS = OFF_AT + 128;
constexpr int OFF_YT = OFF_WS + 512;
constexpr int SSD_LDS = OFF_YT + 128 * 272;
static_assert(SSD_LDS <= 160 * 1024 - 64, "ssd lds");
__device__ void ssd_phase(const Params& p, char* smem) {
  const int tid = phase_tid(), lane = tid & 63, wid = tid >> 6;
  const int r32 = lane & 31, hh = lane >> 5;
  const int pt = wid & 1, lt = wid >> 1;
  float* Ps = (float*)(smem + OFF_P);
  float* Ds = (float*)(smem + OFF_DT);
  const int NI = NSEQ * 16, G = gridDim.x;
  const bool split = G >= 256 && G < NI;
  for (int u = 0;; ++u) {
    int item, dir0, dir1; bool to_yb2 = false;
    if (!split) { item = blockIdx.x + u * G; if (item >= NI) break; dir0 = 0; dir1 = 2; }
    else if (G == 256) {
      int gg, j; xcd_group_map(blockIdx.x, gg, j);
      if (u == 0) { item = gg * 8 + j; dir0 = 0; dir1 = 2; }
      else if (u == 1) { item = G + (gg >> 1) * 8 + j; dir0 = gg & 1; dir1 = dir0 + 1; to_yb2 = true; }
      else break;
    }
    else if (u == 0) { item = blockIdx.x; dir0 = 0; dir1 = 2; }
    else { const int hidx = blockIdx.x + (u - 1) * G; if (hidx >= 2 * (NI - G)) break; item = G + (hidx >> 1); dir0 = hidx & 1; dir1 = dir0 + 1; to_yb2 = true; }
    const int h = item & 15, seq = item >> 4, g = h >> 3;
    for (int dir = dir0; dir < dir1; ++dir) {
      const bool yb2 = (dir == 1) && to_yb2;
      f32x16 sacc;
#pragma unroll
      for (int i = 0; i < 16; ++i) sacc[i] = 0.f;
      const float* dtp = p.dtv + ((size_t)(seq * 2 + dir) * 16 + h) * LP;
      const float* Pp = p.Pv + ((size_t)(seq * 2 + dir) * 16 + h) * LP;
      const float* Ap = p.Atot + ((size_t)(seq * 2 + dir) * 16 + h) * NCH;
      u32x4 rc[4], rbt[4], rx[2];
      float rp = 0.f, rd = 0.f;
      auto gload = [&](int c) {
        const bf16_t* cm = p.Cm + ((size_t)seq * LP + c * 128) * 256 + g * 128;
        const bf16_t* bt = p.BmT + (((size_t)seq * NCH + c) * 2 + g) * 128 * 128;
        const bf16_t* xt = p.XT + (((size_t)seq * NCH + c) * 16 + h) * 64 * 128;
#pragma unroll
        for (int i = 0; i < 4; ++i) { int id = tid + i * 512; int r = id >> 4, k = id & 15;
          rc[i] = *(const u32x4*)(cm + (size_t)r * 256 + k * 8);
          rbt[i] = *(const u32x4*)(bt + (size_t)r * 128 + k * 8); }
#pragma unroll
        for (int i = 0; i < 2; ++i) { int id = tid + i * 512; int r = id >> 4, k = id & 15;
          rx[i] = *(const u32x4*)(xt + (size_t)r * 128 + k * 8); }
        if (tid < 128) { rp = Pp[c * 128 + tid]; rd = dtp[c * 128 + tid]; }
      };
      auto sstore = [&](int cs) {
#pragma unroll
        for (int i = 0; i < 4; ++i) { int id = tid + i * 512; int r = id >> 4, k = id & 15;
          *(u32x4*)(smem + OFF_CC + r * SS_ROW + k * 16) = rc[i];
          *(u32x4*)(smem + OFF_BT + r * SS_ROW + k * 16) = rbt[i]; }
#pragma unroll
        for (int i = 0; i < 2; ++i) { int id = tid + i * 512; int r = id >> 4, k = id & 15;
          char* d = smem + OFF_XT + r * SS_XT + k * 16;
          *(u32x2*)d = (u32x2){rx[i][0], rx[i][1]}; *(u32x2*)(d + 8) = (u32x2){rx[i][2], rx[i][3]}; }
        if (tid < 128) {
          Ps[tid] = rp; Ds[tid] = rd;
          ((float*)(smem + OFF_WS))[tid] = rd * (dir == 0 ? __expf(Ap[cs] - rp) : __expf(-rp));
        }
      };
      const int c_first = dir == 0 ? 0 : NCH - 1, c_last = dir == 0 ? NCH - 1 : 1, c_step = dir == 0 ? 1 : -1;
      lds_barrier();
      gload(c_first);
      if (tid < NCH) ((float*)(smem + OFF_AT))[tid] = Ap[tid];
      for (int i = tid; i < 64 * SS_ROW / 4; i += NTHREADS) ((unsigned*)(smem + OFF_SB))[i] = 0u;
      sstore(c_first);
      lds_barrier();
      for (int c = c_first;; c += c_step) {
        const bool last = (c == c_last);
        const bool first = (c == c_first);
        const float atot = ((const float*)(smem + OFF_AT))[c];
        const int l = lt * 32 + r32;
        const bool emit = (c >= 1) && !first;
        const int yrow = tid >> 2, yseg = tid & 3;
        bf16_t* yp = yb2 ? p.Yb2 + ((size_t)(item - G) * SEQ + (c - 1) * 128 + yrow) * 64 + yseg * 16
                         : p.Y + ((size_t)seq * SEQ + (c - 1) * 128 + yrow) * 1024 + h * 64 + yseg * 16;
        u32x4 yold[2] = {{0u, 0u, 0u, 0u}, {0u, 0u, 0u, 0u}};
        if (emit && !yb2) {
          yold[0] = *(const u32x4*)yp; yold[1] = *(const u32x4*)(yp + 8);
        }
        if (!last) gload(c + c_step);
        if (!last) {
          const int pp = tid >> 3, l0 = (tid & 7) * 16;
          const char* srow = smem + OFF_XT + pp * SS_XT + l0 * 2;
          char* drow = smem + OFF_XW + pp * SS_ROW + l0 * 2;
#pragma unroll
          for (int q4 = 0; q4 < 4; ++q4) {
            u32x2 v = *(const u32x2*)(srow + q4 * 8);
            const f32x4 w = *(const f32x4*)(smem + OFF_WS + (l0 + q4 * 4) * 4);
            u32x2 o;
            o[0] = pk_bf16(bflo(v[0]) * w[0], bfhi(v[0]) * w[1]);
            o[1] = pk_bf16(bflo(v[1]) * w[2], bfhi(v[1]) * w[3]);
            *(u32x2*)(drow + q4 * 8) = o;
          }
        }
        if (emit) {
          const float Pl = Ps[l];
          f32x16 yacc;
#pragma unroll
          for (int i = 0; i < 16; ++i) yacc[i] = 0.f;
#pragma unroll
          for (int ks = 0; ks < 8; ++ks) {
            bf16x8 sf = *(const bf16x8*)(smem + OFF_SB + (pt * 32 + r32) * SS_ROW + ks * 32 + hh * 16);
            bf16x8 cfk = *(const bf16x8*)(smem + OFF_CC + l * SS_ROW + ks * 32 + hh * 16);
            yacc = __builtin_amdgcn_mfma_f32_32x32x16_bf16(sf, cfk, yacc, 0, 0, 0);
          }
          const float ysc = dir == 0 ? __expf(Pl) : __expf(Pl + atot);
#pragma unroll
          for (int g4 = 0; g4 < 4; ++g4)
            *(f32x4*)(smem + OFF_YT + l * 272 + (pt * 32 + g4 * 8 + 4 * hh) * 4) =
                (f32x4){yacc[g4 * 4] * ysc, yacc[g4 * 4 + 1] * ysc, yacc[g4 * 4 + 2] * ysc, yacc[g4 * 4 + 3] * ysc};
        }
        lds_barrier();
        if (emit || (yb2 && c >= 1)) {
          float v[16];
#pragma unroll
          for (int q4 = 0; q4 < 4; ++q4) {
            const f32x4 t4 = emit ? *(const f32x4*)(smem + OFF_YT + yrow * 272 + yseg * 64 + q4 * 16) : (f32x4){0.f, 0.f, 0.f, 0.f};
            v[q4 * 4] = t4[0]; v[q4 * 4 + 1] = t4[1]; v[q4 * 4 + 2] = t4[2]; v[q4 * 4 + 3] = t4[3];
          }
          u32x4 w0, w1;
#pragma unroll
          for (int j = 0; j < 4; ++j) {
            w0[j] = pk_bf16(v[2 * j] + bflo(yold[0][j]), v[2 * j + 1] + bfhi(yold[0][j]));
            w1[j] = pk_bf16(v[8 + 2 * j] + bflo(yold[1][j]), v[8 + 2 * j + 1] + bfhi(yold[1][j]));
          }
          *(u32x4*)yp = w0; *(u32x4*)(yp + 8) = w1;
        }
        if (!last) {
          const float dec = __expf(atot);
#pragma unroll
          for (int i = 0; i < 16; ++i) sacc[i] *= dec;
#pragma unroll
          for (int ks = 0; ks < 8; ++ks) {
            bf16x8 xf = *(const bf16x8*)(smem + OFF_XW + (pt * 32 + r32) * SS_ROW + ks * 32 + hh * 16);
            bf16x8 bfg = *(const bf16x8*)(smem + OFF_BT + (lt * 32 + r32) * SS_ROW + ks * 32 + hh * 16);
            sacc = __builtin_amdgcn_mfma_f32_32x32x16_bf16(bfg, xf, sacc, 0, 0, 0);
          }
#pragma unroll
          for (int g4 = 0; g4 < 4; ++g4)
            *(u32x2*)(smem + OFF_SB + (pt * 32 + r32) * SS_ROW + (lt * 32 + g4 * 8 + 4 * hh) * 2) =
                (u32x2){pk_bf16(sacc[g4 * 4], sacc[g4 * 4 + 1]), pk_bf16(sacc[g4 * 4 + 2], sacc[g4 * 4 + 3])};
        }
        lds_barrier();
        if (last) break;
        sstore(c + c_step);
        lds_barrier();
      }
    }
  }
  lds_barrier();
}

__device__ void gate_phase(const Params& p) {
  const int lane = phase_tid() & 63, wid = phase_tid() >> 6;
  const int G = gridDim.x;
  const bool split = G >= 256 && G < NSEQ * 16;
  struct In { u32x4 y[2], z[2], y2[2], o; };
  auto load = [&](In& d, int row) {
#pragma unroll
    for (int c = 0; c < 2; ++c) {
      d.y[c] = *(const u32x4*)(p.Y + (size_t)row * 1024 + c * 512 + lane * 8);
      d.z[c] = *(const u32x4*)(p.z + (size_t)row * 1024 + c * 512 + lane * 8);
      const int item = (row >> 11) * 16 + c * 8 + (lane >> 3);
      d.y2[c] = (u32x4){0u, 0u, 0u, 0u};
      if (split && item >= G) d.y2[c] = *(const u32x4*)(p.Yb2 + ((size_t)(item - G) * SEQ + (row & (SEQ - 1))) * 64 + (lane & 7) * 8);
    }
    d.o = *(const u32x4*)(p.o + (size_t)row * 512 + lane * 8);
  };
  const int stride = gridDim.x * 8;
  int row = blockIdx.x * 8 + wid;
  In cur, nxt;
  if (row < TX) load(cur, row);
  for (; row < TX; row += stride) {
    if (row + stride < TX) load(nxt, row + stride);
    float v[16];
    float ss = 0.f;
#pragma unroll
    for (int c = 0; c < 2; ++c) {
#pragma unroll
      for (int j = 0; j < 4; ++j) {
        float a = (bflo(cur.y[c][j]) + bflo(cur.y2[c][j])) * silu_f(bflo(cur.z[c][j])), b2 = (bfhi(cur.y[c][j]) + bfhi(cur.y2[c][j])) * silu_f(bfhi(cur.z[c][j]));
        v[c * 8 + 2 * j] = a; v[c * 8 + 2 * j + 1] = b2; ss += a * a + b2 * b2;
      }
    }
    const float r = rsqrtf(wave_sum(ss) * (1.f / 1024.f) + EPS);
#pragma unroll
    for (int c = 0; c < 2; ++c) {
      const float* g = p.ssm_norm_g + c * 512 + lane * 8;
      u32x4 w;
#pragma unroll
      for (int j = 0; j < 4; ++j) w[j] = pk_bf16(v[c * 8 + 2 * j] * r * g[2 * j], v[c * 8 + 2 * j + 1] * r * g[2 * j + 1]);
      *(u32x4*)(p.ycat + (size_t)row * 1536 + c * 512 + lane * 8) = w;
    }
    {
      const u32x4 o = cur.o;
      float f[8] = {bflo(o[0]), bfhi(o[0]), bflo(o[1]), bfhi(o[1]), bflo(o[2]), bfhi(o[2]), bflo(o[3]), bfhi(o[3])};
      float s2 = 0.f;
#pragma unroll
      for (int j = 0; j < 8; ++j) s2 += f[j] * f[j];
      const float r2 = rsqrtf(wave_sum(s2) * (1.f / 512.f) + EPS);
      const float* g = p.attn_norm_g + lane * 8;
      u32x4 w;
#pragma unroll
      for (int j = 0; j < 4; ++j) w[j] = pk_bf16(f[2 * j] * r2 * g[2 * j], f[2 * j + 1] * r2 * g[2 * j + 1]);
      *(u32x4*)(p.ycat + (size_t)row * 1536 + 1024 + lane * 8) = w;
    }
    cur = nxt;
  }
}

__device__ void ln1_phase(const Params& p) {
  const int lane = phase_tid() & 63, wid = phase_tid() >> 6;
  const int stride = gridDim.x * 8;
  int row = blockIdx.x * 8 + wid;
  u32x4 nx[2];
  if (row < TX) { nx[0] = *(const u32x4*)(p.pre + (size_t)row * DM + lane * 8); nx[1] = *(const u32x4*)(p.pre + (size_t)row * DM + 512 + lane * 8); }
  for (; row < TX; row += stride) {
    const u32x4 cu[2] = {nx[0], nx[1]};
    if (row + stride < TX) { nx[0] = *(const u32x4*)(p.pre + (size_t)(row + stride) * DM + lane * 8); nx[1] = *(const u32x4*)(p.pre + (size_t)(row + stride) * DM + 512 + lane * 8); }
    float v[16];
#pragma unroll
    for (int c = 0; c < 2; ++c) {
#pragma unroll
      for (int j = 0; j < 4; ++j) { v[c * 8 + 2 * j] = bflo(cu[c][j]); v[c * 8 + 2 * j + 1] = bfhi(cu[c][j]); }
    }
    float s = 0.f;
#pragma unroll
    for (int j = 0; j < 16; ++j) s += v[j];
    const float mu = wave_sum(s) * (1.f / DM);
    float s2 = 0.f;
#pragma unroll
    for (int j = 0; j < 16; ++j) { float d = v[j] - mu; s2 += d * d; }
    const float rstd = rsqrtf(wave_sum(s2) * (1.f / DM) + EPS);
#pragma unroll
    for (int c = 0; c < 2; ++c) {
      const float* g = p.ln1_g + c * 512 + lane * 8; const float* b = p.ln1_b + c * 512 + lane * 8;
      float o[8];
#pragma unroll
      for (int j = 0; j < 8; ++j) o[j] = (v[c * 8 + j] - mu) * rstd * g[j] + b[j];
      *(u32x4*)(p.h1 + (size_t)row * DM + c * 512 + lane * 8) = pack8(o);
      float am = 0.f;
#pragma unroll
      for (int j = 0; j < 8; ++j) am = fmaxf(am, fabsf(o[j]));
      am = fmaxf(am, __builtin_bit_cast(float, __builtin_amdgcn_update_dpp(0, __builtin_bit_cast(int, am), 0x128, 0xf, 0xf, true)));
      am = fmaxf(am, __builtin_bit_cast(float, __builtin_amdgcn_update_dpp(0, __builtin_bit_cast(int, am), 0x124, 0xf, 0xf, true)));
      am = fmaxf(am, __builtin_bit_cast(float, __builtin_amdgcn_update_dpp(0, __builtin_bit_cast(int, am), 0x122, 0xf, 0xf, true)));
      am = fmaxf(am, __builtin_bit_cast(float, __builtin_amdgcn_update_dpp(0, __builtin_bit_cast(int, am), 0x121, 0xf, 0xf, true)));
      const float sc = am > 0.f ? am * (1.f / 127.f) : 1.f;
      const float inv = 1.f / sc;
      unsigned w0 = 0u, w1 = 0u;
#pragma unroll
      for (int j = 0; j < 4; ++j) {
        w0 |= ((unsigned)__float2int_rn(o[j] * inv) & 255u) << (8 * j);
        w1 |= ((unsigned)__float2int_rn(o[4 + j] * inv) & 255u) << (8 * j);
      }
      *(u32x2*)(p.h1q + (size_t)row * DM + c * 512 + lane * 8) = (u32x2){w0, w1};
      if ((lane & 15) == 0) p.sx[(size_t)row * 8 + c * 4 + (lane >> 4)] = sc;
    }
  }
}

template <bool INT8>
__device__ void quant_rows(const float* __restrict__ src, unsigned char* __restrict__ dstq, float* __restrict__ scl) {
  const int lane = phase_tid() & 63, wid = phase_tid() >> 6;
  for (int e = blockIdx.x * 8 + wid; e < 16384; e += gridDim.x * 8) {
    const float* r = src + (size_t)e * 1024 + lane * 4;
    f32x4 a[4];
#pragma unroll
    for (int j = 0; j < 4; ++j) a[j] = *(const f32x4*)(r + j * 256);
    float m = 0.f;
#pragma unroll
    for (int j = 0; j < 4; ++j)
#pragma unroll
      for (int k = 0; k < 4; ++k) m = fmaxf(m, fabsf(a[j][k]));
#pragma unroll
    for (int o = 32; o >= 1; o >>= 1) m = fmaxf(m, __shfl_xor(m, o));
    const float sc = m > 0.f ? m * (INT8 ? (1.f / 127.f) : (1.f / 240.f)) : 1.f;
    const float inv = 1.f / sc;
#pragma unroll
    for (int j = 0; j < 4; ++j) {
      unsigned w;
      if (INT8) {
        w = 0u;
#pragma unroll
        for (int k = 0; k < 4; ++k) w |= ((unsigned)__float2int_rn(a[j][k] * inv) & 255u) << (8 * k);
      } else {
        int t = __builtin_amdgcn_cvt_pk_fp8_f32(a[j][0] * inv, a[j][1] * inv, 0, false);
        t = __builtin_amdgcn_cvt_pk_fp8_f32(a[j][2] * inv, a[j][3] * inv, t, true);
        w = (unsigned)t;
      }
      *(unsigned*)(dstq + ((size_t)(j * 2 + (lane >> 5)) * 16384 + e) * 128 + (lane & 31) * 4) = w;
    }
    if (lane == 0) scl[e] = sc;
  }
}

__device__ __forceinline__ float dpp_add8(float v) {
  v += __builtin_bit_cast(float, __builtin_amdgcn_update_dpp(0, __builtin_bit_cast(int, v), 0xB1, 0xf, 0xf, true));
  v += __builtin_bit_cast(float, __builtin_amdgcn_update_dpp(0, __builtin_bit_cast(int, v), 0x4E, 0xf, 0xf, true));
  v += __builtin_bit_cast(float, __builtin_amdgcn_update_dpp(0, __builtin_bit_cast(int, v), 0x141, 0xf, 0xf, true));
  return v;
}
__device__ __forceinline__ void fp8x16_to_f32(u32x4 w, float (&f)[16]) {
#pragma unroll
  for (int j = 0; j < 4; ++j) {
    f32x2_t lo = __builtin_amdgcn_cvt_pk_f32_fp8((int)w[j], false);
    f32x2_t hi = __builtin_amdgcn_cvt_pk_f32_fp8((int)w[j], true);
    f[4 * j] = lo[0]; f[4 * j + 1] = lo[1]; f[4 * j + 2] = hi[0]; f[4 * j + 3] = hi[1];
  }
}

__device__ void peer_u_phase(const Params& p, char* smem) {
  const int lane = phase_tid() & 63, wid = phase_tid() >> 6;
  const int sg = lane >> 3, q = lane & 7;
  const int nr = gridDim.x >> 3;
  if ((int)blockIdx.x >= nr * 8) return;
  const volatile LAS unsigned* st = (const volatile LAS unsigned*)(smem + LDS_BYTES - 32);
  const bool xok = st[4] != 0u;
  const int slice = xok ? (int)st[2] : (int)(blockIdx.x & 7), rank = xok ? (int)st[3] : (int)(blockIdx.x >> 3);
  const unsigned char* Us = p.Uq + (size_t)slice * 16384 * 128 + q * 16;
  const int stride = nr * 8;
  int t = rank * 8 + wid;
  if (t >= TX) return;
  struct Ids { u32x4 e[2]; u32x4 xq; float sx; };
  auto load_ids = [&](Ids& d, int tt) {
    tt = tt < TX ? tt : TX - 1;
    const unsigned short* ep = p.experts + (size_t)tt * 128 + sg * 16;
    d.e[0] = *(const u32x4*)ep; d.e[1] = *(const u32x4*)(ep + 8);
    d.xq = *(const u32x4*)(p.h1q + (size_t)tt * DM + slice * 128 + q * 16);
    d.sx = p.sx[(size_t)tt * 8 + slice];
  };
  auto issue = [&](u32x4 (&uq)[8], const u32x4& ew) {
#pragma unroll
    for (int j = 0; j < 4; ++j) {
      uq[2 * j] = *(const u32x4*)(Us + (size_t)(ew[j] & 0xffffu) * 128);
      uq[2 * j + 1] = *(const u32x4*)(Us + (size_t)(ew[j] >> 16) * 128);
    }
  };
  auto compute = [&](const u32x4 (&uq)[8], const u32x4& xq, float sxv, float (&pdv)[8]) {
#pragma unroll
    for (int i = 0; i < 8; ++i) {
      int d = 0;
#pragma unroll
      for (int j = 0; j < 4; ++j) d = __builtin_amdgcn_sdot4((int)uq[i][j], (int)xq[j], d, false);
      d += __builtin_amdgcn_update_dpp(0, d, 0xB1, 0xf, 0xf, true);
      d += __builtin_amdgcn_update_dpp(0, d, 0x4E, 0xf, 0xf, true);
      d += __builtin_amdgcn_update_dpp(0, d, 0x141, 0xf, 0xf, true);
      pdv[i] = (float)d * sxv;
    }
  };
  auto step = [&](Ids& cur, Ids& nxt, Ids& nn, u32x4 (&P)[8], u32x4 (&Q)[8], u32x4 (&R)[8]) -> bool {
    const bool has1 = t + stride < TX;
    issue(R, nxt.e[0]);
    load_ids(nn, t + 2 * stride);
    float pa[8], pb[8];
    compute(P, cur.xq, cur.sx, pa);
    issue(P, nxt.e[1]);
    compute(Q, cur.xq, cur.sx, pb);
    if (q == 0) {
      bf16_t* dst = p.pd + ((size_t)slice * TX + t) * 128 + sg * 16;
      *(u32x4*)dst = (u32x4){pk_bf16(pa[0], pa[1]), pk_bf16(pa[2], pa[3]), pk_bf16(pa[4], pa[5]), pk_bf16(pa[6], pa[7])};
      *(u32x4*)(dst + 8) = (u32x4){pk_bf16(pb[0], pb[1]), pk_bf16(pb[2], pb[3]), pk_bf16(pb[4], pb[5]), pk_bf16(pb[6], pb[7])};
    }
    return has1;
  };
  Ids A, B, C;
  u32x4 X[8], Y[8], Z[8];
  load_ids(A, t);
  load_ids(B, t + stride);
  issue(X, A.e[0]);
  issue(Y, A.e[1]);
  for (;;) {
    if (!step(A, B, C, X, Y, Z)) break;
    t += stride;
    if (!step(B, C, A, Z, X, Y)) break;
    t += stride;
    if (!step(C, A, B, Y, Z, X)) break;
    t += stride;
  }
}

__device__ void peer_c_phase(const Params& p) {
  const size_t n4 = (size_t)TX * 128 / 4;
  const int tid = phase_tid();
  for (size_t i0 = (size_t)blockIdx.x * NTHREADS; i0 < n4; i0 += (size_t)gridDim.x * NTHREADS) {
    const size_t i = i0 + tid;
    f32x4 s = {0.f, 0.f, 0.f, 0.f};
#pragma unroll
    for (int sl = 0; sl < 8; ++sl) {
      const u32x2 w = *(const u32x2*)(p.pd + (size_t)sl * TX * 128 + i * 4);
      s[0] += bflo(w[0]); s[1] += bfhi(w[0]); s[2] += bflo(w[1]); s[3] += bfhi(w[1]);
    }
    const f32x4 g = *(const f32x4*)(p.gates + i * 4);
    const u32x2 ew = *(const u32x2*)(p.experts + i * 4);
    const int ev[4] = {(int)(ew[0] & 0xffffu), (int)(ew[0] >> 16), (int)(ew[1] & 0xffffu), (int)(ew[1] >> 16)};
    float c[4];
    float am = 0.f;
#pragma unroll
    for (int j = 0; j < 4; ++j) {
      const float d = s[j] * p.su[ev[j]];
      c[j] = g[j] * 0.5f * d * (1.f + erff(d * 0.70710678118654752f)) * p.sv[ev[j]];
      am = fmaxf(am, fabsf(c[j]));
    }
#pragma unroll
    for (int o = 16; o >= 1; o >>= 1) am = fmaxf(am, __shfl_xor(am, o));
    const float sc = am > 0.f ? am * (1.f / 240.f) : 1.f;
    const float inv = 1.f / sc;
    int w = __builtin_amdgcn_cvt_pk_fp8_f32(c[0] * inv, c[1] * inv, 0, false);
    w = __builtin_amdgcn_cvt_pk_fp8_f32(c[2] * inv, c[3] * inv, w, true);
    const size_t t = i >> 5; const int gq = (int)(i & 31);
    const int c4 = gq & 3, sgq = gq >> 2, a4 = sgq >> 2, r4 = sgq & 3;
    unsigned outw = 0u;
#pragma unroll
    for (int m = 0; m < 4; ++m) {
      const int srcl = (tid & 32) + (4 * a4 + m) * 4 + c4;
      const unsigned vm = (unsigned)__builtin_amdgcn_ds_bpermute(srcl * 4, w);
      outw |= ((vm >> (8 * r4)) & 255u) << (8 * m);
    }
    ((unsigned*)(p.cq + t * 128))[(4 * c4 + r4) * 2 + a4] = outw;
    if (gq == 0) p.csc[t] = sc;
  }
}

typedef int v2i_t __attribute__((ext_vector_type(2)));
constexpr int PV_BLK = 1024 + 32;
constexpr int PV_WAVE_LDS = 16 * PV_BLK + 512;
static_assert(8 * PV_WAVE_LDS <= 160 * 1024 - 64, "peer v lds");
__device__ void peer_v_phase(const Params& p, char* smem) {
  const int lane = phase_tid() & 63, wid = __builtin_amdgcn_readfirstlane(phase_tid() >> 6);
  const int sg = (lane >> 2) & 7, q = (lane >> 5) * 4 + (lane & 3);
  const int kg = lane >> 4;
  const int nr = gridDim.x >> 3;
  if ((int)blockIdx.x >= nr * 8) return;
  const volatile LAS unsigned* st = (const volatile LAS unsigned*)(smem + LDS_BYTES - 32);
  const bool xok = st[4] != 0u;
  const int slice = xok ? (int)st[2] : (int)(blockIdx.x & 7), rank = xok ? (int)st[3] : (int)(blockIdx.x >> 3);
  const unsigned char* Vs = p.Vq + (size_t)slice * 16384 * 128 + q * 16;
  LAS char* wb = (LAS char*)smem + wid * PV_WAVE_LDS;
  const int stride = nr * 8;
  int t = rank * 8 + wid;
  if (t >= TX) return;
  struct Ids { u32x4 e[2]; u32x2 a[4]; float sc; };
  auto load_ids = [&](Ids& d, int tt) {
    tt = tt < TX ? tt : TX - 1;
    const unsigned short* ep = p.experts + (size_t)tt * 128 + sg * 16;
    d.e[0] = *(const u32x4*)ep; d.e[1] = *(const u32x4*)(ep + 8);
    const unsigned char* cp = p.cq + (size_t)tt * 128 + kg * 8;
#pragma unroll
    for (int ks = 0; ks < 4; ++ks) d.a[ks] = *(const u32x2*)(cp + ks * 32);
    d.sc = p.csc[tt];
  };
  auto issue = [&](u32x4 (&vq)[8], const u32x4& ew) {
#pragma unroll
    for (int j = 0; j < 4; ++j) {
      vq[2 * j] = *(const u32x4*)(Vs + (size_t)(ew[j] & 0xffffu) * 128);
      vq[2 * j + 1] = *(const u32x4*)(Vs + (size_t)(ew[j] >> 16) * 128);
    }
  };
  auto commit = [&](int half, const u32x4 (&vq)[8]) {
#pragma unroll
    for (int j = 0; j < 8; ++j) *(LAS u32x4*)(wb + (half * 8 + j) * PV_BLK + lane * 16) = vq[j];
  };
  f32x4 acc[8];
  const int troff = ((lane & 15) >> 1) * 64 + (lane & 1) * 8;
  auto consume = [&](int half, const Ids& d) {
#pragma unroll
    for (int k2 = 0; k2 < 2; ++k2) {
      const u32x2 av = d.a[half * 2 + k2];
      const long a = (long)(((unsigned long long)av[1] << 32) | (unsigned long long)av[0]);
      const LAS char* blk = wb + (half * 8 + k2 * 4 + kg) * PV_BLK + troff;
#pragma unroll
      for (int nt = 0; nt < 8; ++nt) {
        const v2i_t bv = __builtin_amdgcn_ds_read_tr8_b64_v2i32((LAS v2i_t*)(blk + (nt >> 2) * 512 + (nt & 3) * 16));
        const long bl = (long)(((unsigned long long)(unsigned)bv[1] << 32) | (unsigned long long)(unsigned)bv[0]);
        acc[nt] = __builtin_amdgcn_mfma_f32_16x16x32_fp8_fp8(a, bl, acc[nt], 0, 0, 0);
      }
    }
  };
  auto step = [&](Ids& cur, Ids& nxt, Ids& nn, u32x4 (&P)[8], u32x4 (&Q)[8], u32x4 (&R)[8]) -> bool {
    const bool has1 = t + stride < TX;
    issue(R, nxt.e[0]);
    load_ids(nn, t + 2 * stride);
    const bf16_t* xp = p.h1 + (size_t)t * DM + slice * 128 + (lane & 7) * 16;
    const u32x4 xa = *(const u32x4*)xp, xb = *(const u32x4*)(xp + 8);
#pragma unroll
    for (int nt = 0; nt < 8; ++nt) acc[nt] = (f32x4){0.f, 0.f, 0.f, 0.f};
    commit(0, P);
    consume(0, cur);
    issue(P, nxt.e[1]);
    commit(1, Q);
    consume(1, cur);
    LAS float* yt = (LAS float*)(wb + 16 * PV_BLK);
    if (lane < 16) {
#pragma unroll
      for (int nt = 0; nt < 8; ++nt) yt[nt * 16 + lane] = acc[nt][0];
    }
    asm volatile("s_waitcnt lgkmcnt(0)" ::: "memory");
    if (lane < 8) {
      float v[16];
#pragma unroll
      for (int j = 0; j < 4; ++j) { const f32x4 f = *(const LAS f32x4*)(yt + lane * 16 + j * 4); v[4 * j] = f[0]; v[4 * j + 1] = f[1]; v[4 * j + 2] = f[2]; v[4 * j + 3] = f[3]; }
      float xs[16];
#pragma unroll
      for (int j = 0; j < 4; ++j) { xs[2 * j] = bflo(xa[j]); xs[2 * j + 1] = bfhi(xa[j]); xs[8 + 2 * j] = bflo(xb[j]); xs[8 + 2 * j + 1] = bfhi(xb[j]); }
      bf16_t* dst = p.pre2 + (size_t)t * DM + slice * 128 + lane * 16;
      u32x4 w0, w1;
#pragma unroll
      for (int j = 0; j < 4; ++j) {
        w0[j] = pk_bf16(ALPHA * xs[2 * j] + cur.sc * v[2 * j], ALPHA * xs[2 * j + 1] + cur.sc * v[2 * j + 1]);
        w1[j] = pk_bf16(ALPHA * xs[8 + 2 * j] + cur.sc * v[8 + 2 * j], ALPHA * xs[8 + 2 * j + 1] + cur.sc * v[8 + 2 * j + 1]);
      }
      *(u32x4*)dst = w0; *(u32x4*)(dst + 8) = w1;
    }
    return has1;
  };
  Ids A, B, C;
  u32x4 X[8], Y[8], Z[8];
  load_ids(A, t);
  load_ids(B, t + stride);
  issue(X, A.e[0]);
  issue(Y, A.e[1]);
  for (;;) {
    if (!step(A, B, C, X, Y, Z)) break;
    t += stride;
    if (!step(B, C, A, Z, X, Y)) break;
    t += stride;
    if (!step(C, A, B, Y, Z, X)) break;
    t += stride;
  }
}

__device__ void ln2_phase(const Params& p) {
  const int lane = phase_tid() & 63, wid = phase_tid() >> 6;
  const int stride = gridDim.x * 8;
  int row = blockIdx.x * 8 + wid;
  u32x2 nx[4];
  if (row < TX) {
#pragma unroll
    for (int c = 0; c < 4; ++c) nx[c] = *(const u32x2*)(p.pre2 + (size_t)row * DM + c * 256 + lane * 4); }
  for (; row < TX; row += stride) {
    float* dst = p.out + (size_t)row * DM;
    float v[16];
#pragma unroll
    for (int c = 0; c < 4; ++c) { v[c * 4] = bflo(nx[c][0]); v[c * 4 + 1] = bfhi(nx[c][0]); v[c * 4 + 2] = bflo(nx[c][1]); v[c * 4 + 3] = bfhi(nx[c][1]); }
    if (row + stride < TX) {
#pragma unroll
      for (int c = 0; c < 4; ++c) nx[c] = *(const u32x2*)(p.pre2 + (size_t)(row + stride) * DM + c * 256 + lane * 4); }
    float s = 0.f;
#pragma unroll
    for (int j = 0; j < 16; ++j) s += v[j];
    const float mu = wave_sum(s) * (1.f / DM);
    float s2 = 0.f;
#pragma unroll
    for (int j = 0; j < 16; ++j) { float d = v[j] - mu; s2 += d * d; }
    const float rstd = rsqrtf(wave_sum(s2) * (1.f / DM) + EPS);
#pragma unroll
    for (int c = 0; c < 4; ++c) {
      const f32x4 g = *(const f32x4*)(p.ln2_g + c * 256 + lane * 4), bb = *(const f32x4*)(p.ln2_b + c * 256 + lane * 4);
      f32x4 o;
#pragma unroll
      for (int j = 0; j < 4; ++j) o[j] = (v[c * 4 + j] - mu) * rstd * g[j] + bb[j];
      *(f32x4*)(dst + c * 256 + lane * 4) = o;
    }
  }
}


#define XB_TMO      128
#define XB_XCNT(j)  (256  + 64 * (j))
#define XB_XSUB(j)  (1280 + 64 * (j))
#define XB_XGEN(j)  (2304 + 64 * (j))
#define XB_TOP      3328
#define XB_TOPGEN   3392
#define XCD_BAR_WORDS 3456
#define XB_SPIN_CAP (1u << 22)
__device__ __forceinline__ unsigned xb_ld(unsigned* p)              { return __hip_atomic_load(p, __ATOMIC_RELAXED, __HIP_MEMORY_SCOPE_AGENT); }
__device__ __forceinline__ unsigned xb_add(unsigned* p, unsigned v) { return __hip_atomic_fetch_add(p, v, __ATOMIC_RELAXED, __HIP_MEMORY_SCOPE_AGENT); }
__device__ __forceinline__ unsigned xb_xcc_id() { return (unsigned)__builtin_amdgcn_s_getreg((3 << 11) | 20) & 0xFu; }
#define XB_SPIN(cond, bar) do { unsigned _sp = 0; while (cond) { __builtin_amdgcn_s_sleep(1); \
    if ((++_sp & 255u) == 0u) { if (xb_ld(&(bar)[XB_TMO])) break; if (_sp > XB_SPIN_CAP) { atomicAdd(&(bar)[XB_TMO], 1u); break; } } } } while (0)
struct XcdBarrier { unsigned* bar; unsigned x; volatile LAS unsigned* st; };
__device__ __forceinline__ XcdBarrier xcd_barrier_post(unsigned* bar, volatile LAS unsigned* st) {
  XcdBarrier b; b.bar = bar; b.x = xb_xcc_id(); b.st = st;
  if (threadIdx.x == 0) (void)xb_add(&bar[XB_XCNT(b.x)], 1u);
  return b;
}
__device__ __forceinline__ void xcd_barrier_complete(unsigned* bar, unsigned x, unsigned& nloc, unsigned& nx) {
  const unsigned G = gridDim.x * gridDim.y * gridDim.z;
  unsigned sum, cnt, mine, sp = 0u;
  for (;;) {
    sum = 0u; cnt = 0u; mine = 0u;
#pragma unroll
    for (unsigned j = 0; j < 16; ++j) { const unsigned c = xb_ld(&bar[XB_XCNT(j)]); sum += c; cnt += (c > 0u) ? 1u : 0u; mine = (j == x) ? c : mine; }
    if (sum == G) break;
    __builtin_amdgcn_s_sleep(1);
    if ((++sp & 255u) == 0u) { if (xb_ld(&bar[XB_TMO])) break; if (sp > XB_SPIN_CAP) { atomicAdd(&bar[XB_TMO], 1u); break; } }
  }
  nloc = mine > 0u ? mine : 1u; nx = cnt > 0u ? cnt : 1u;
}
__device__ __forceinline__ void xcd_barrier(const XcdBarrier& b) {
  asm volatile("s_waitcnt vmcnt(0)" ::: "memory");
  __syncthreads();
  if (threadIdx.x == 0) {
    unsigned* bar = b.bar;
    __builtin_amdgcn_s_waitcnt(0);
    unsigned nloc = b.st[0], nx = b.st[1];
    if (nloc == 0u) { xcd_barrier_complete(bar, b.x, nloc, nx); b.st[0] = nloc; b.st[1] = nx; }
    const unsigned old = xb_add(&bar[XB_XSUB(b.x)], 1u);
    const unsigned gen = old / nloc;
    if (old + 1u == (gen + 1u) * nloc) {
      __builtin_amdgcn_fence(__ATOMIC_RELEASE, "agent");
      asm volatile("s_waitcnt vmcnt(0)" ::: "memory");
      const unsigned og = xb_add(&bar[XB_TOP], 1u);
      const unsigned tg = og / nx;
      if (og + 1u == (tg + 1u) * nx) xb_add(&bar[XB_TOPGEN], 1u);
      else XB_SPIN(xb_ld(&bar[XB_TOPGEN]) == tg, bar);
      __builtin_amdgcn_fence(__ATOMIC_ACQUIRE, "agent");
      xb_add(&bar[XB_XGEN(b.x)], 1u);
      asm volatile("s_waitcnt vmcnt(0)" ::: "memory");
    } else {
      XB_SPIN(xb_ld(&bar[XB_XGEN(b.x)]) == gen, bar);
      __builtin_amdgcn_fence(__ATOMIC_ACQUIRE, "agent");
      asm volatile("s_waitcnt vmcnt(0)" ::: "memory");
    }
  }
  __syncthreads();
}

template <int PH>
__device__ __forceinline__ void run_phase(const Params& p, char* smem) {
  if constexpr (PH == 0) {
    transpose_convert(p.w_in, p.WinT, 1024, 3264, DINP, smem);
    transpose_convert(p.w_uq, p.WuqT, 384, 768, 768, smem);
    for (int i = blockIdx.x * NTHREADS + threadIdx.x; i < 512 * 256; i += gridDim.x * NTHREADS) {
      const int j = i >> 8, k = i & 255;
      const float* src = p.w_ukv + (size_t)k * 1024 + (j >> 6) * 128 + (j & 63);
      p.WkT[i] = f2bf(src[0]); p.WvT[i] = f2bf(src[64]);
    }
    transpose_convert(p.w_out, p.WoutT, 1536, 1024, 1024, smem);
    fold_peer(p, smem);
    ln_in_phase(p);
  } else if constexpr (PH == 1) {
    pg8::run(smem, p.h0, p.WinT, TP, DINP, 1024, pg8::EpiBf16S{p.z, 1024, 1024, p.xbc_raw, 1536, 2560, p.rest, 768});
  } else if constexpr (PH == 2) {
    conv_phase(p, smem);
    token_phase(p);
    dt_phase(p);
  } else if constexpr (PH == 3) {
    pg8::run(smem, p.cqn, p.WuqT, TX, 768, 384, pg8::EpiBf16S{p.q, 768, 1 << 30, nullptr, 0, 1 << 30, nullptr, 0});
    pg8::run(smem, p.ckvn, p.WkT, TP, 512, 256, pg8::EpiBf16S{p.Kb, 512, 1 << 30, nullptr, 0, 1 << 30, nullptr, 0});
    pg8::run(smem, p.WvT, p.ckvn, 512, TP, 256, pg8::EpiBf16S{p.vT, TP, 1 << 30, nullptr, 0, 1 << 30, nullptr, 0});
  } else if constexpr (PH == 4) {
    attn_phase(p, smem);
  } else if constexpr (PH == 5) {
    ssd_phase(p, smem);
  } else if constexpr (PH == 6) {
    gate_phase(p);
  } else if constexpr (PH == 7) {
    pg8::run(smem, p.ycat, p.WoutT, TX, 1024, 1536, pg8::EpiOutRes{p.pre, p.h0});
  } else if constexpr (PH == 8) {
    ln1_phase(p);
    quant_rows<true>(p.peer_u, p.Uq, p.su);
    quant_rows<false>(p.peer_v, p.Vq, p.sv);
  } else if constexpr (PH == 9) {
    pg8::run_drained(smem, p.h1, p.WpT, TX, 2048, 1024, pg8::EpiPeerScore{p.experts, p.gates});
  } else if constexpr (PH == 11) {
    peer_u_phase(p, smem);
  } else if constexpr (PH == 12) {
    peer_c_phase(p);
  } else if constexpr (PH == 13) {
    peer_v_phase(p, smem);
  } else if constexpr (PH == 14) {
    ln2_phase(p);
  } else if constexpr (PH == 15) {
    ssd_diag_phase(p, smem);
  }
}

__global__ void __launch_bounds__(NTHREADS) mega_kernel(Params p) {
  extern __shared__ __attribute__((aligned(16))) char smem[];
  cg::grid_group grid = cg::this_grid();
  volatile LAS unsigned* st = (volatile LAS unsigned*)(smem + LDS_BYTES - 32);
  if (threadIdx.x == 0) {
    st[0] = 0u; st[1] = 0u;
    const unsigned xcc = xb_xcc_id();
    st[2] = xcc; st[3] = xb_add(&p.bar[xcc], 1u);
  }
  __syncthreads();
  XcdBarrier xb = xcd_barrier_post(p.bar, st);
  run_phase<0>(p, smem); grid.sync();
  if (threadIdx.x == 0) {
    unsigned ok = (gridDim.x & 7u) == 0u ? 1u : 0u;
    for (unsigned j = 0; j < 16; ++j) { const unsigned c = xb_ld(&p.bar[j]); if (c != (j < 8 ? gridDim.x >> 3 : 0u)) ok = 0u; }
    st[4] = ok;
  }
  __syncthreads();
  run_phase<1>(p, smem); xcd_barrier(xb);
  run_phase<2>(p, smem); xcd_barrier(xb);
  run_phase<15>(p, smem); xcd_barrier(xb);
  run_phase<5>(p, smem); xcd_barrier(xb);
  run_phase<3>(p, smem); xcd_barrier(xb);
  run_phase<4>(p, smem); xcd_barrier(xb);
  run_phase<6>(p, smem); xcd_barrier(xb);
  run_phase<7>(p, smem); xcd_barrier(xb);
  run_phase<8>(p, smem); xcd_barrier(xb);
  run_phase<9>(p, smem); xcd_barrier(xb);
  run_phase<11>(p, smem); xcd_barrier(xb);
  run_phase<12>(p, smem); xcd_barrier(xb);
  run_phase<13>(p, smem); xcd_barrier(xb);
  run_phase<14>(p, smem);
}

extern "C" void kernel_launch(void* const* d_in, const int* in_sizes, int n_in,
                              void* d_out, int out_size, void* d_ws, size_t ws_size,
                              hipStream_t stream) {
  Params p{};
  const float** in = (const float**)&p.x_prompt;
  for (int i = 0; i < 28; ++i) in[i] = (const float*)d_in[i];
  p.out = (float*)d_out;
  char* ws = (char*)d_ws;
  size_t off = 0;
  auto take = [&](size_t bytes) { char* r = ws + off; off += (bytes + 255) & ~(size_t)255; return r; };
  p.h0 = (bf16_t*)take((size_t)TP * 1024 * 2);
  p.WinT = (bf16_t*)take((size_t)DINP * 1024 * 2);
  p.WuqT = (bf16_t*)take((size_t)768 * 384 * 2);
  p.WkT = (bf16_t*)take((size_t)512 * 256 * 2);
  p.WvT = (bf16_t*)take((size_t)512 * 256 * 2);
  p.WoutT = (bf16_t*)take((size_t)1024 * 1536 * 2);
  p.WpT = (bf16_t*)take((size_t)2048 * 1024 * 2);
  char* zreg = take((size_t)TP * 1024 * 2);
  char* r1 = take((size_t)TP * 1536 * 2);
  char* r2 = take((size_t)TP * 768 * 2);
  p.cqn = (bf16_t*)take((size_t)TP * 384 * 2);
  p.ckvn = (bf16_t*)take((size_t)TP * 256 * 2);
  p.kr = (bf16_t*)take((size_t)TP * 32 * 2);
  p.dtv = (float*)take((size_t)NSEQ * 2 * 16 * LP * 4);
  p.Pv = (float*)take((size_t)NSEQ * 2 * 16 * LP * 4);
  p.Atot = (float*)take((size_t)NSEQ * 2 * 16 * NCH * 4);
  p.bar = (unsigned*)take((size_t)XCD_BAR_WORDS * 4);
  if (off > ws_size) { fprintf(stderr, "workspace too small: need %zu have %zu\n", off, ws_size); return; }
  p.z = (bf16_t*)zreg;
  p.xbc_raw = (bf16_t*)r1;
  p.rest = (bf16_t*)r2;
  char* dout = (char*)d_out;
  p.XT = (bf16_t*)dout;
  p.Cm = (bf16_t*)(dout + (size_t)NSEQ * NCH * 16 * 64 * 128 * 2);
  p.Bm = p.Cm + (size_t)NSEQ * LP * 256;
  p.BmT = p.Bm + (size_t)NSEQ * LP * 256;
  p.pre = (bf16_t*)d_out;
  p.Kb = (bf16_t*)dout;
  p.vT = p.Kb + (size_t)TP * 512;
  p.o = p.vT + (size_t)512 * TP;
  p.Y = (bf16_t*)r1;
  p.Yb2 = p.Y + (size_t)TX * 1024;
  p.q = (bf16_t*)r2;
  p.ycat = (bf16_t*)r2;
  p.h1 = p.h0;
  p.Uq = (unsigned char*)zreg;
  p.Vq = p.Uq + (size_t)8 * 16384 * 128;
  p.su = (float*)(p.Vq + (size_t)8 * 16384 * 128);
  p.sv = p.su + 16384;
  p.sx = p.sv + 16384;
  p.h1q = (unsigned char*)(p.sx + (size_t)TX * 8);
  p.pd = (bf16_t*)d_out;
  p.cq = (unsigned char*)r2;
  p.csc = (float*)(r2 + (size_t)8 * 1024 * 1024);
  p.pre2 = (bf16_t*)(r2 + (size_t)16 * 1024 * 1024);
  p.experts = (unsigned short*)(r1 + (size_t)TX * 256 * 4);
  p.gates = (float*)(r1 + (size_t)TX * 256 * 4 + (size_t)TX * 128 * 4);

  static int grid_blocks = 0;
  if (!grid_blocks) {
    int dev = 0, cus = 0, per_cu = 0;
    (void)hipGetDevice(&dev);
    (void)hipDeviceGetAttribute(&cus, hipDeviceAttributeMultiprocessorCount, dev);
    (void)hipFuncSetAttribute((const void*)mega_kernel, hipFuncAttributeMaxDynamicSharedMemorySize, (int)LDS_BYTES);
    (void)hipOccupancyMaxActiveBlocksPerMultiprocessor(&per_cu, mega_kernel, NTHREADS, LDS_BYTES);
    if (per_cu > 1) per_cu = 1;
    grid_blocks = cus * per_cu;
  }
  (void)hipMemsetAsync(p.bar, 0, (size_t)XCD_BAR_WORDS * 4, stream);
  void* args[] = {&p};
  hipError_t e = hipLaunchCooperativeKernel((void*)mega_kernel, dim3(grid_blocks), dim3(NTHREADS), args, LDS_BYTES, stream);
  if (e != hipSuccess) fprintf(stderr, "cooperative launch failed: %s (grid %d)\n", hipGetErrorString(e), grid_blocks);
}
```

Measured before the change: 2.894 ms.

## Apply many micro-optimizations across reductions, epilogues, PEER, barrier and token phases

Replaces shuffle-based wave reductions with DPP and permlane swap sequences. Swaps the ds_bpermute epilogue transpose for an LDS store and reload. Reworks the PEER top-k merge, softmax and expert-weight MFMA to use the larger 16x16x128 fp8 scaled MFMA. It also prefetches token-phase rows, rotates GEMM tile start offsets, and uses nontemporal stores for the output. The two-level XCD barrier is flattened into a single counter spin, and the initial grid.sync is replaced by that barrier. These broad changes risk correctness subtleties in barrier semantics and lane mappings.

```diff
diff --git a/kernel.hip b/kernel.hip
--- a/kernel.hip
+++ b/kernel.hip
@@ -63,11 +63,20 @@
   return __builtin_bit_cast(unsigned, b);
 }
 __device__ __forceinline__ bf16_t f2bf(float f) { return (bf16_t)(pk_bf16(f, 0.f) & 0xffffu); }
-__device__ __forceinline__ float wave_sum(float v) {
-#pragma unroll
-  for (int o = 32; o >= 1; o >>= 1) v += __shfl_xor(v, o);
-  return v;
-}
+template <int CTRL> __device__ __forceinline__ float dpp_f(float v) { return __builtin_bit_cast(float, __builtin_amdgcn_update_dpp(0, __builtin_bit_cast(int, v), CTRL, 0xf, 0xf, true)); }
+template <int CTRL> __device__ __forceinline__ unsigned dpp_u(unsigned v) { return (unsigned)__builtin_amdgcn_update_dpp(0, (int)v, CTRL, 0xf, 0xf, true); }
+__device__ __forceinline__ unsigned lane_xor1(unsigned v) { return dpp_u<0xB1>(v); }
+__device__ __forceinline__ unsigned lane_xor2(unsigned v) { return dpp_u<0x4E>(v); }
+__device__ __forceinline__ float row16_sum(float v) {
+  v += dpp_f<0xB1>(v); v += dpp_f<0x4E>(v); v += dpp_f<0x141>(v); v += dpp_f<0x140>(v); return v; }
+__device__ __forceinline__ float row16_max(float v) {
+  v = fmaxf(v, dpp_f<0xB1>(v)); v = fmaxf(v, dpp_f<0x4E>(v)); v = fmaxf(v, dpp_f<0x141>(v)); v = fmaxf(v, dpp_f<0x140>(v)); return v; }
+__device__ __forceinline__ float swap16_sum(float v) { auto r = __builtin_amdgcn_permlane16_swap(__float_as_uint(v), __float_as_uint(v), false, false); return __uint_as_float(r[0]) + __uint_as_float(r[1]); }
+__device__ __forceinline__ float swap32_sum(float v) { auto r = __builtin_amdgcn_permlane32_swap(__float_as_uint(v), __float_as_uint(v), false, false); return __uint_as_float(r[0]) + __uint_as_float(r[1]); }
+__device__ __forceinline__ float swap16_max(float v) { auto r = __builtin_amdgcn_permlane16_swap(__float_as_uint(v), __float_as_uint(v), false, false); return fmaxf(__uint_as_float(r[0]), __uint_as_float(r[1])); }
+__device__ __forceinline__ float swap32_max(float v) { auto r = __builtin_amdgcn_permlane32_swap(__float_as_uint(v), __float_as_uint(v), false, false); return fmaxf(__uint_as_float(r[0]), __uint_as_float(r[1])); }
+__device__ __forceinline__ float wave_sum(float v) { return swap32_sum(swap16_sum(row16_sum(v))); }
+__device__ __forceinline__ float wave_max(float v) { return swap32_max(swap16_max(row16_max(v))); }
 __device__ __forceinline__ void fast_sincos(float ang, float& sn, float& cs) {
   const float r = __builtin_amdgcn_fractf(ang * 0.15915494309189535f);
   sn = __builtin_amdgcn_sinf(r); cs = __builtin_amdgcn_cosf(r);
@@ -391,7 +400,7 @@
       PG8_STAGE(PG8_SB(1, 1), b3 + hstep, voffB);
       PG8_WAIT_V(6); PG8_BAR; PG8_MMA(1, 1, At, B1); PG8_BAR;
     }
-    if constexpr (!Epi::AFTER_DRAIN) { E(acc, cur, wr, wc, fr, fq); S.done(cur); }
+    if constexpr (!Epi::AFTER_DRAIN) { E(acc, cur, wr, wc, fr, fq, lds); S.done(cur); }
     if (!has_next) break;
 #pragma unroll
     for (int a = 0; a < 2; ++a)
@@ -421,12 +430,14 @@
 struct EpiBf16S {
   static constexpr bool PERM = true, AFTER_DRAIN = false;
   bf16_t* d0; int ld0; int c0; bf16_t* d1; int ld1; int c1; bf16_t* d2; int ld2;
-  __device__ __forceinline__ void operator()(const f32x4 (&acc)[2][2][4][2], const Unit& u, int wr, int wc, int fr, int fq) const {
+  __device__ __forceinline__ void operator()(const f32x4 (&acc)[2][2][4][2], const Unit& u, int wr, int wc, int fr, int fq, LAS unsigned char* lds) const {
     const int colt = u.pn * BM;
     bf16_t* base; int ld;
     if (colt < c0) { base = d0 + colt; ld = ld0; } else if (colt < c1) { base = d1 + (colt - c0); ld = ld1; } else { base = d2 + (colt - c1); ld = ld2; }
     const int L = fq * 16 + fr;
-    const int srcl = ((L & 3) * 16 + (L >> 2)) * 4;
+    LAS unsigned char* xp = lds + 131072 + (wr * 4 + wc) * 1280;
+    LAS unsigned char* xw = xp + fr * 80 + fq * 16;
+    const LAS unsigned char* xr = xp + (L >> 2) * 80 + (L & 3) * 16;
     const int row0 = u.pm * BM + wr * 64 + (L >> 2), col0 = wc * 32 + 8 * (L & 3);
 #pragma unroll
     for (int ai = 0; ai < 2; ++ai)
@@ -437,9 +448,8 @@
         for (int bj = 0; bj < 2; ++bj) {
           const f32x4 v0 = acc[ai][bj][m][0], v1 = acc[ai][bj][m][1];
           u32x4 w; w[0] = pk_bf16(v0[0], v0[1]); w[1] = pk_bf16(v0[2], v0[3]); w[2] = pk_bf16(v1[0], v1[1]); w[3] = pk_bf16(v1[2], v1[3]);
-          u32x4 x;
-#pragma unroll
-          for (int k = 0; k < 4; ++k) x[k] = (unsigned)__builtin_amdgcn_ds_bpermute(srcl, (int)w[k]);
+          *(LAS u32x4*)xw = w;
+          const u32x4 x = *(const LAS u32x4*)xr;
           *(u32x4*)(rowp + bj * HALF) = x;
         }
       }
@@ -448,7 +458,7 @@
 struct EpiOutRes {
   static constexpr bool PERM = true, AFTER_DRAIN = false;
   bf16_t* pre; const bf16_t* h0;
-  __device__ __forceinline__ void operator()(const f32x4 (&acc)[2][2][4][2], const Unit& u, int wr, int wc, int fr, int fq) const {
+  __device__ __forceinline__ void operator()(const f32x4 (&acc)[2][2][4][2], const Unit& u, int wr, int wc, int fr, int fq, LAS unsigned char* lds) const {
     const int row0 = u.pm * BM + wr * 64 + fr, col0 = u.pn * BM + wc * 32 + 8 * fq;
 #pragma unroll
     for (int ai = 0; ai < 2; ++ai)
@@ -515,75 +525,73 @@
       {
         unsigned o[16];
 #pragma unroll
-        for (int k = 0; k < 16; ++k) o[k] = __shfl_xor(v[k], 1);
+        for (int k = 0; k < 16; ++k) o[k] = lane_xor1(v[k]);
         merge16_desc(v, o);
       }
       unsigned w[16];
 #pragma unroll
-      for (int k = 0; k < 16; ++k) w[k] = __shfl_xor(v[k], 2);
-      unsigned v0[16], v1[16];
-#pragma unroll
-      for (int k = 0; k < 16; ++k) { unsigned a0 = v[k], b0 = w[k]; asm volatile("" : "+v"(a0), "+v"(b0)); v0[k] = j ? b0 : a0; v1[k] = j ? a0 : b0; }
+      for (int k = 0; k < 16; ++k) w[k] = lane_xor2(v[k]);
       unsigned char* ib = ibase + row * 32;
       if ((tid & 3) == 0) {
 #pragma unroll
         for (int q4 = 0; q4 < 4; ++q4) {
           unsigned x0 = 0u, x1 = 0u;
 #pragma unroll
-          for (int k = 0; k < 4; ++k) { x0 |= (127u - (v0[q4 * 4 + k] & 127u)) << (8 * k); x1 |= (127u - (v1[q4 * 4 + k] & 127u)) << (8 * k); }
+          for (int k = 0; k < 4; ++k) { x0 |= (127u - (v[q4 * 4 + k] & 127u)) << (8 * k); x1 |= (127u - (w[q4 * 4 + k] & 127u)) << (8 * k); }
           ((unsigned*)ib)[q4] = x0; ((unsigned*)ib)[4 + q4] = x1;
         }
       }
       float f1[16], f2[16];
 #pragma unroll
-      for (int k = 0; k < 16; ++k) { f1[k] = keyf(v0[k] & ~127u); f2[k] = keyf(v1[k] & ~127u); }
+      for (int k = 0; k < 16; ++k) { f1[k] = keyf(v[k] & ~127u); f2[k] = keyf(w[k] & ~127u); }
       unsigned c[16];
       {
         const int qd_ = tid & 3;
         const bool q1 = qd_ == 1, q2 = qd_ == 2, q3 = qd_ == 3;
-        { const float xa = f1[0], xb = (q3 ? f2[3] : (q2 ? f2[2] : (q1 ? f2[1] : f2[0]))); const unsigned tg = (q3 ? 252u : (q2 ? 253u : (q1 ? 254u : 255u))); c[0] = (fkey(xa + xb) & ~255u) | tg; }
-        { const float xa = f1[0], xb = (q3 ? f2[7] : (q2 ? f2[6] : (q1 ? f2[5] : f2[4]))); const unsigned tg = (q3 ? 248u : (q2 ? 249u : (q1 ? 250u : 251u))); c[1] = (fkey(xa + xb) & ~255u) | tg; }
-        { const float xa = f1[0], xb = (q3 ? f2[11] : (q2 ? f2[10] : (q1 ? f2[9] : f2[8]))); const unsigned tg = (q3 ? 244u : (q2 ? 245u : (q1 ? 246u : 247u))); c[2] = (fkey(xa + xb) & ~255u) | tg; }
-        { const float xa = f1[0], xb = (q3 ? f2[15] : (q2 ? f2[14] : (q1 ? f2[13] : f2[12]))); const unsigned tg = (q3 ? 240u : (q2 ? 241u : (q1 ? 242u : 243u))); c[3] = (fkey(xa + xb) & ~255u) | tg; }
-        { const float xa = f1[1], xb = (q3 ? f2[3] : (q2 ? f2[2] : (q1 ? f2[1] : f2[0]))); const unsigned tg = (q3 ? 236u : (q2 ? 237u : (q1 ? 238u : 239u))); c[4] = (fkey(xa + xb) & ~255u) | tg; }
-        { const float xa = f1[1], xb = (q3 ? f2[7] : (q2 ? f2[6] : (q1 ? f2[5] : f2[4]))); const unsigned tg = (q3 ? 232u : (q2 ? 233u : (q1 ? 234u : 235u))); c[5] = (fkey(xa + xb) & ~255u) | tg; }
-        { const float xa = f1[2], xb = (q3 ? f2[3] : (q2 ? f2[2] : (q1 ? f2[1] : f2[0]))); const unsigned tg = (q3 ? 220u : (q2 ? 221u : (q1 ? 222u : 223u))); c[6] = (fkey(xa + xb) & ~255u) | tg; }
-        { const float xa = (q3 ? f1[3] : (q2 ? f1[3] : (q1 ? f1[3] : f1[2]))), xb = (q3 ? f2[2] : (q2 ? f2[1] : (q1 ? f2[0] : f2[4]))); const unsigned tg = (q3 ? 205u : (q2 ? 206u : (q1 ? 207u : 219u))); c[7] = (fkey(xa + xb) & ~255u) | tg; }
-        { const float xa = (q3 ? f1[4] : (q2 ? f1[4] : (q1 ? f1[4] : f1[3]))), xb = (q3 ? f2[2] : (q2 ? f2[1] : (q1 ? f2[0] : f2[3]))); const unsigned tg = (q3 ? 189u : (q2 ? 190u : (q1 ? 191u : 204u))); c[8] = (fkey(xa + xb) & ~255u) | tg; }
-        { const float xa = (q3 ? f1[6] : (q2 ? f1[6] : f1[5])), xb = (q3 ? f2[1] : (q2 ? f2[0] : (q1 ? f2[1] : f2[0]))); const unsigned tg = (q3 ? 158u : (q2 ? 159u : (q1 ? 174u : 175u))); c[9] = (fkey(xa + xb) & ~255u) | tg; }
-        { const float xa = (q3 ? f1[9] : (q2 ? f1[8] : f1[7])), xb = (q3 ? f2[0] : (q2 ? f2[0] : (q1 ? f2[1] : f2[0]))); const unsigned tg = (q3 ? 111u : (q2 ? 127u : (q1 ? 142u : 143u))); c[10] = (fkey(xa + xb) & ~255u) | tg; }
-        { const float xa = (q3 ? f1[13] : (q2 ? f1[12] : (q1 ? f1[11] : f1[10]))), xb = f2[0]; const unsigned tg = (q3 ? 47u : (q2 ? 63u : (q1 ? 79u : 95u))); c[11] = (fkey(xa + xb) & ~255u) | tg; }
+        { const float xa = (q3 ? f1[3] : (q2 ? f1[2] : f1[0])), xb = (q3 ? f2[0] : (q2 ? f2[0] : (q1 ? f2[1] : f2[0]))); const unsigned tg = (q3 ? 252u : (q2 ? 253u : (q1 ? 254u : 255u))); c[0] = (fkey(xa + xb) & ~255u) | tg; }
+        { const float xa = (q3 ? f1[7] : (q2 ? f1[6] : f1[0])), xb = (q3 ? f2[0] : (q2 ? f2[0] : (q1 ? f2[5] : f2[4]))); const unsigned tg = (q3 ? 248u : (q2 ? 249u : (q1 ? 250u : 251u))); c[1] = (fkey(xa + xb) & ~255u) | tg; }
+        { const float xa = (q3 ? f1[11] : (q2 ? f1[10] : f1[0])), xb = (q3 ? f2[0] : (q2 ? f2[0] : (q1 ? f2[9] : f2[8]))); const unsigned tg = (q3 ? 244u : (q2 ? 245u : (q1 ? 246u : 247u))); c[2] = (fkey(xa + xb) & ~255u) | tg; }
+        { const float xa = (q3 ? f1[15] : (q2 ? f1[14] : f1[0])), xb = (q3 ? f2[0] : (q2 ? f2[0] : (q1 ? f2[13] : f2[12]))); const unsigned tg = (q3 ? 240u : (q2 ? 241u : (q1 ? 242u : 243u))); c[3] = (fkey(xa + xb) & ~255u) | tg; }
+        { const float xa = (q3 ? f1[3] : (q2 ? f1[2] : f1[1])), xb = (q3 ? f2[1] : (q2 ? f2[1] : (q1 ? f2[1] : f2[0]))); const unsigned tg = (q3 ? 236u : (q2 ? 237u : (q1 ? 238u : 239u))); c[4] = (fkey(xa + xb) & ~255u) | tg; }
+        { const float xa = (q3 ? f1[7] : (q2 ? f1[6] : f1[1])), xb = (q3 ? f2[1] : (q2 ? f2[1] : (q1 ? f2[5] : f2[4]))); const unsigned tg = (q3 ? 232u : (q2 ? 233u : (q1 ? 234u : 235u))); c[5] = (fkey(xa + xb) & ~255u) | tg; }
+        { const float xa = (q3 ? f1[3] : f1[2]), xb = (q3 ? f2[2] : (q2 ? f2[2] : (q1 ? f2[1] : f2[0]))); const unsigned tg = (q3 ? 220u : (q2 ? 221u : (q1 ? 222u : 223u))); c[6] = (fkey(xa + xb) & ~255u) | tg; }
+        { const float xa = (q3 ? f1[2] : (q2 ? f1[1] : (q1 ? f1[3] : f1[2]))), xb = (q3 ? f2[3] : (q2 ? f2[3] : (q1 ? f2[0] : f2[4]))); const unsigned tg = (q3 ? 205u : (q2 ? 206u : (q1 ? 207u : 219u))); c[7] = (fkey(xa + xb) & ~255u) | tg; }
+        { const float xa = (q3 ? f1[2] : (q2 ? f1[1] : (q1 ? f1[4] : f1[3]))), xb = (q3 ? f2[4] : (q2 ? f2[4] : (q1 ? f2[0] : f2[3]))); const unsigned tg = (q3 ? 189u : (q2 ? 190u : (q1 ? 191u : 204u))); c[8] = (fkey(xa + xb) & ~255u) | tg; }
+        { const float xa = (q3 ? f1[1] : (q2 ? f1[0] : f1[5])), xb = (q3 ? f2[6] : (q2 ? f2[6] : (q1 ? f2[1] : f2[0]))); const unsigned tg = (q3 ? 158u : (q2 ? 159u : (q1 ? 174u : 175u))); c[9] = (fkey(xa + xb) & ~255u) | tg; }
+        { const float xa = (q3 ? f1[0] : (q2 ? f1[0] : f1[7])), xb = (q3 ? f2[9] : (q2 ? f2[8] : (q1 ? f2[1] : f2[0]))); const unsigned tg = (q3 ? 111u : (q2 ? 127u : (q1 ? 142u : 143u))); c[10] = (fkey(xa + xb) & ~255u) | tg; }
+        { const float xa = (q3 ? f1[0] : (q2 ? f1[0] : (q1 ? f1[11] : f1[10]))), xb = (q3 ? f2[13] : (q2 ? f2[12] : f2[0])); const unsigned tg = (q3 ? 47u : (q2 ? 63u : (q1 ? 79u : 95u))); c[11] = (fkey(xa + xb) & ~255u) | tg; }
         { const float xa = (q3 ? -3.0e38f : (q2 ? -3.0e38f : (q1 ? f1[15] : f1[14]))), xb = (q3 ? 0.f : (q2 ? 0.f : f2[0])); const unsigned tg = (q3 ? 0u : (q2 ? 0u : (q1 ? 15u : 31u))); c[12] = (fkey(xa + xb) & ~255u) | tg; }
         c[13] = 0u; c[14] = 0u; c[15] = 0u;
         sort16_desc(c);
         unsigned o[16];
 #pragma unroll
-        for (int k = 0; k < 16; ++k) o[k] = __shfl_xor(c[k], 1);
+        for (int k = 0; k < 16; ++k) o[k] = lane_xor1(c[k]);
         merge16_desc(c, o);
 #pragma unroll
-        for (int k = 0; k < 16; ++k) o[k] = __shfl_xor(c[k], 2);
+        for (int k = 0; k < 16; ++k) o[k] = lane_xor2(c[k]);
         merge16_desc(c, o);
       }
-      float e[16];
       const float mx = keyf(c[0] & ~255u);
-      float sum = 0.f;
-#pragma unroll
-      for (int k = 0; k < 16; ++k) { e[k] = __expf(keyf(c[k] & ~255u) - mx); sum += e[k]; }
+      const int qd = tid & 3;
+      unsigned mykey[4]; float ev[4]; float part = 0.f;
+#pragma unroll
+      for (int k = 0; k < 4; ++k) {
+        unsigned k0 = c[k], k1 = c[4 + k], k2 = c[8 + k], k3 = c[12 + k];
+        asm volatile("" : "+v"(k0), "+v"(k1), "+v"(k2), "+v"(k3));
+        mykey[k] = qd == 0 ? k0 : qd == 1 ? k1 : qd == 2 ? k2 : k3;
+        ev[k] = __expf(keyf(mykey[k] & ~255u) - mx); part += ev[k];
+      }
+      float sum = part + dpp_f<0xB1>(part); sum += dpp_f<0x4E>(sum);
       const float inv = 1.f / sum;
       asm volatile("s_waitcnt lgkmcnt(0)" ::: "memory");
-      const int qd = tid & 3;
       const size_t idx = ((size_t)(u.pm * BM + ai * HALF + row) * 8 + u.pn) * 16 + qd * 4;
       unsigned ew[2]; float gt[4];
 #pragma unroll
       for (int k = 0; k < 4; ++k) {
-        unsigned k0 = c[k], k1 = c[4 + k], k2 = c[8 + k], k3 = c[12 + k]; float e0 = e[k], e1 = e[4 + k], e2 = e[8 + k], e3 = e[12 + k];
-        asm volatile("" : "+v"(k0), "+v"(k1), "+v"(k2), "+v"(k3), "+v"(e0), "+v"(e1), "+v"(e2), "+v"(e3));
-        const unsigned key = qd == 0 ? k0 : qd == 1 ? k1 : qd == 2 ? k2 : k3;
-        const float ev = qd == 0 ? e0 : qd == 1 ? e1 : qd == 2 ? e2 : e3;
-        const unsigned ab = 255u - (key & 255u);
+        const unsigned ab = 255u - (mykey[k] & 255u);
         const unsigned ex = (unsigned)ib[ab >> 4] * 128u + (unsigned)ib[16 + (ab & 15)];
         if (k & 1) ew[k >> 1] |= ex << 16; else ew[k >> 1] = ex;
-        gt[k] = ev * inv;
+        gt[k] = ev[k] * inv;
       }
       *(u32x2*)(experts + idx) = (u32x2){ew[0], ew[1]};
       *(f32x4*)(gates + idx) = (f32x4){gt[0], gt[1], gt[2], gt[3]};
@@ -600,8 +608,8 @@
   }
 }
 template <class Epi>
-__device__ __forceinline__ void run(char* smem, const bf16_t* A, const bf16_t* Bt, int M, int N, int K, const Epi& E) {
-  StaticOrder S; S.init(M, N, gridDim.x, blockIdx.x);
+__device__ __forceinline__ void run(char* smem, const bf16_t* A, const bf16_t* Bt, int M, int N, int K, const Epi& E, int rot = 0) {
+  StaticOrder S; S.init(M, N, gridDim.x, (int)((blockIdx.x + gridDim.x - (unsigned)rot % gridDim.x) % gridDim.x));
   gemm_phase((LAS unsigned char*)smem, Gemm{A, Bt, M, N, K}, S, E);
 }
 }
@@ -633,7 +641,7 @@
     }
     __syncthreads();
     if (item + (int)gridDim.x < NSEQ * NCH * 24) gload(item + gridDim.x);
-    const int ch = tid & 63, l0 = (tid >> 6) * 16;
+    const int ch = tid & 63, l0 = __builtin_amdgcn_readfirstlane(tid >> 6) * 16;
     const int gch = cb * 64 + ch;
     float w[5];
 #pragma unroll
@@ -675,47 +683,59 @@
 
 __device__ void token_phase(const Params& p) {
   const int lane = phase_tid() & 63, wid = phase_tid() >> 6;
-  for (int row = blockIdx.x * 8 + wid; row < TP; row += gridDim.x * 8) {
+  const int stride = gridDim.x * 8;
+  float gq[6], gk[4];
+#pragma unroll
+  for (int j = 0; j < 6; ++j) gq[j] = p.q_norm_g[lane * 6 + j];
+#pragma unroll
+  for (int j = 0; j < 4; ++j) gk[j] = p.kv_norm_g[lane * 4 + j];
+  const float inv = exp2f(-(float)(lane & 15) * (13.287712379549449f / 16.f));
+  struct In { unsigned a0, a1, a2; u32x2 a; bf16_t x1, x2; };
+  auto load = [&](In& d, int row) {
+    const bf16_t* src = p.rest + (size_t)row * 768;
+    const unsigned* s = (const unsigned*)(src + 32) + lane * 3;
+    d.a0 = s[0]; d.a1 = s[1]; d.a2 = s[2];
+    d.a = *(const u32x2*)(src + 416 + lane * 4);
+    d.x1 = src[672 + (lane & 15)]; d.x2 = src[688 + (lane & 15)];
+  };
+  int row = blockIdx.x * 8 + wid;
+  In cur, nxt;
+  if (row < TM) load(cur, row);
+  for (; row < TP; row += stride) {
+    if (row + stride < TM) load(nxt, row + stride);
     if (row >= TM) {
       unsigned* dq = (unsigned*)(p.cqn + (size_t)row * 384) + lane * 3;
       dq[0] = 0u; dq[1] = 0u; dq[2] = 0u;
       *(u32x2*)(p.ckvn + (size_t)row * 256 + lane * 4) = (u32x2){0u, 0u};
       continue;
     }
-    const bf16_t* src = p.rest + (size_t)row * 768;
     {
-      const unsigned* s = (const unsigned*)(src + 32) + lane * 3;
-      unsigned a0 = s[0], a1 = s[1], a2 = s[2];
-      float v[6] = {bflo(a0), bfhi(a0), bflo(a1), bfhi(a1), bflo(a2), bfhi(a2)};
+      float v[6] = {bflo(cur.a0), bfhi(cur.a0), bflo(cur.a1), bfhi(cur.a1), bflo(cur.a2), bfhi(cur.a2)};
       float ss = 0.f;
 #pragma unroll
       for (int j = 0; j < 6; ++j) ss += v[j] * v[j];
       const float r = rsqrtf(wave_sum(ss) * (1.f / 384.f) + EPS);
-      const float* g = p.q_norm_g + lane * 6;
       unsigned* d = (unsigned*)(p.cqn + (size_t)row * 384) + lane * 3;
-      d[0] = pk_bf16(v[0] * r * g[0], v[1] * r * g[1]);
-      d[1] = pk_bf16(v[2] * r * g[2], v[3] * r * g[3]);
-      d[2] = pk_bf16(v[4] * r * g[4], v[5] * r * g[5]);
+      d[0] = pk_bf16(v[0] * r * gq[0], v[1] * r * gq[1]);
+      d[1] = pk_bf16(v[2] * r * gq[2], v[3] * r * gq[3]);
+      d[2] = pk_bf16(v[4] * r * gq[4], v[5] * r * gq[5]);
     }
     {
-      u32x2 a = *(const u32x2*)(src + 416 + lane * 4);
-      float v[4] = {bflo(a[0]), bfhi(a[0]), bflo(a[1]), bfhi(a[1])};
+      float v[4] = {bflo(cur.a[0]), bfhi(cur.a[0]), bflo(cur.a[1]), bfhi(cur.a[1])};
       float ss = v[0] * v[0] + v[1] * v[1] + v[2] * v[2] + v[3] * v[3];
       const float r = rsqrtf(wave_sum(ss) * (1.f / 256.f) + EPS);
-      const float* g = p.kv_norm_g + lane * 4;
       u32x2 w;
-      w[0] = pk_bf16(v[0] * r * g[0], v[1] * r * g[1]); w[1] = pk_bf16(v[2] * r * g[2], v[3] * r * g[3]);
+      w[0] = pk_bf16(v[0] * r * gk[0], v[1] * r * gk[1]); w[1] = pk_bf16(v[2] * r * gk[2], v[3] * r * gk[3]);
       *(u32x2*)(p.ckvn + (size_t)row * 256 + lane * 4) = w;
     }
     if (lane < 16) {
       const float pos = (float)(row < TX ? NMETA + (row & (SEQ - 1)) : row - TX);
-      const float inv = exp2f(-(float)lane * (13.287712379549449f / 16.f));
-      const float ang = pos * inv;
-      float sn, cs; fast_sincos(ang, sn, cs);
-      const float x1 = bf2f(src[672 + lane]), x2 = bf2f(src[688 + lane]);
+      float sn, cs; fast_sincos(pos * inv, sn, cs);
+      const float x1 = bf2f(cur.x1), x2 = bf2f(cur.x2);
       p.kr[(size_t)row * 32 + lane] = f2bf(x1 * cs - x2 * sn);
       p.kr[(size_t)row * 32 + 16 + lane] = f2bf(x1 * sn + x2 * cs);
     }
+    cur = nxt;
   }
 }
 
@@ -753,7 +773,7 @@
 #pragma unroll
       for (int o = 1; o < 64; o <<= 1) { float t = __shfl_up(incl, o); if (lane >= o) incl += t; }
       const float excl = incl - s2;
-      const float tot = __shfl(incl, 63);
+      const float tot = __builtin_bit_cast(float, __builtin_amdgcn_readlane(__builtin_bit_cast(int, incl), 63));
       const size_t base = ((size_t)(seq * 2 + dir) * 16 + h) * LP + c * 128 + lane * 2;
       float P0, P1;
       if (dir == 0) { P0 = excl + da[0]; P1 = incl; } else { P0 = -excl; P1 = -(excl + da[0]); }
@@ -812,32 +832,27 @@
     for (int i = 0; i < 16; ++i) { oacc[0][i] = 0.f; oacc[1][i] = 0.f; negm[i] = 0.f; }
     float l_run = 0.f;
 
-    u32x4 rk, rkr, rv;
+    u32x4 rk, rv; u32x2 rkr;
     const bf16_t* vTb = p.vT + (size_t)(h * 64) * TP;
+    const int st_key = tid >> 3, st_ch = tid & 7;
     auto gload = [&](int kt) {
-      const u32x4 zero = {0u, 0u, 0u, 0u};
-      if (kt < 32) {
-        { int key = tid >> 3, ch = tid & 7;
-          rk = *(const u32x4*)(p.Kb + ((size_t)seq * SEQ + kt * 64 + key) * 512 + h * 64 + ch * 8); }
-        if (tid < 256) { int key = tid >> 2, ch = tid & 3;
-          rkr = *(const u32x4*)(p.kr + ((size_t)seq * SEQ + kt * 64 + key) * 32 + ch * 8); }
-        { int dv = tid >> 3, ch = tid & 7;
-          rv = *(const u32x4*)(vTb + (size_t)dv * TP + seq * SEQ + kt * 64 + ch * 8); }
-      } else {
-        { int key = tid >> 3, ch = tid & 7;
-          rk = key < 16 ? *(const u32x4*)(p.Kb + (size_t)(TX + key) * 512 + h * 64 + ch * 8) : zero; }
-        if (tid < 256) { int key = tid >> 2, ch = tid & 3;
-          rkr = key < 16 ? *(const u32x4*)(p.kr + (size_t)(TX + key) * 32 + ch * 8) : zero; }
-        { int dv = tid >> 3, ch = tid & 7;
-          rv = ch < 2 ? *(const u32x4*)(vTb + (size_t)dv * TP + TX + ch * 8) : zero; }
-      }
+      const bool meta = kt >= 32;
+      const int krow = meta ? TX + (st_key & 15) : seq * SEQ + kt * 64 + st_key;
+      const int vcol = meta ? TX + (st_ch & 1) * 8 : seq * SEQ + kt * 64 + st_ch * 8;
+      const u32x4 k_ = *(const u32x4*)(p.Kb + (size_t)krow * 512 + h * 64 + st_ch * 8);
+      const u32x2 r_ = *(const u32x2*)(p.kr + (size_t)krow * 32 + st_ch * 4);
+      const u32x4 v_ = *(const u32x4*)(vTb + (size_t)st_key * TP + vcol);
+      const bool kz = meta && st_key >= 16, vz = meta && st_ch >= 2;
+#pragma unroll
+      for (int i = 0; i < 4; ++i) { rk[i] = kz ? 0u : k_[i]; rv[i] = vz ? 0u : v_[i]; }
+      rkr[0] = kz ? 0u : r_[0]; rkr[1] = kz ? 0u : r_[1];
     };
     auto sstore = [&](int st) {
       char* ks = smem + st * ATT_STAGE; char* vs = ks + 64 * KS_STRIDE;
-      { int key = tid >> 3, ch = tid & 7; *(u32x4*)(ks + key * KS_STRIDE + ch * 16) = rk; }
-      if (tid < 256) { int key = tid >> 2, ch = tid & 3; *(u32x4*)(ks + key * KS_STRIDE + 128 + ch * 16) = rkr; }
-      { int dv = tid >> 3, ch = tid & 7; char* d = vs + dv * VS_STRIDE + ch * 16;
-        *(u32x2*)d = (u32x2){rv[0], rv[1]}; *(u32x2*)(d + 8) = (u32x2){rv[2], rv[3]}; }
+      *(u32x4*)(ks + st_key * KS_STRIDE + st_ch * 16) = rk;
+      *(u32x2*)(ks + st_key * KS_STRIDE + 128 + st_ch * 8) = rkr;
+      char* d = vs + st_key * VS_STRIDE + st_ch * 16;
+      *(u32x2*)d = (u32x2){rv[0], rv[1]}; *(u32x2*)(d + 8) = (u32x2){rv[2], rv[3]};
     };
     lds_barrier();
     gload(0); sstore(0);
@@ -853,11 +868,13 @@
 #pragma unroll
         for (int t2 = 0; t2 < 2; ++t2) kfr[ks][t2] = *(const bf16x8*)(ks_ + (t2 * 32 + r32) * KS_STRIDE + ks * 32 + hh * 16);
       __builtin_amdgcn_sched_barrier(0);
+      __builtin_amdgcn_s_setprio(1);
 #pragma unroll
       for (int ks = 0; ks < 6; ++ks)
 #pragma unroll
         for (int t2 = 0; t2 < 2; ++t2)
           sacc[t2] = __builtin_amdgcn_mfma_f32_32x32x16_bf16(kfr[ks][t2], qf[ks], ks == 0 ? negm : sacc[t2], 0, 0, 0);
+      __builtin_amdgcn_s_setprio(0);
       __builtin_amdgcn_sched_barrier(0);
       u32x2 vfa[2][2][2], vfb[2][2][2];
 #pragma unroll
@@ -885,7 +902,7 @@
         for (int t2 = 0; t2 < 2; ++t2)
 #pragma unroll
           for (int i = 0; i < 16; ++i) mx = fmaxf(mx, sacc[t2][i]);
-        mx = fmaxf(mx, __shfl_xor(mx, 32));
+        mx = swap32_max(mx);
         if (kt == 0 || __any(mx > 8.f)) {
           const float d = kt == 0 ? mx : fmaxf(mx, 0.f);
           const float alpha = kt == 0 ? 1.f : __builtin_amdgcn_exp2f(-d);
@@ -922,7 +939,7 @@
       lds_barrier();
     }
     {
-      const float l_tot = l_run + __shfl_xor(l_run, 32);
+      const float l_tot = swap32_sum(l_run);
       const float inv = __builtin_amdgcn_rcpf(l_tot);
       const int qi = qb * 256 + wid * 32 + r32;
       bf16_t* op = p.o + ((size_t)seq * SEQ + qi) * 512 + h * 64;
@@ -967,7 +984,7 @@
       for (int i = 0; i < 2; ++i) { int id = tid + i * 512; int r = id >> 4, k = id & 15;
         char* d = smem + DG_XT + buf * 64 * SS_XT + r * SS_XT + k * 16;
         *(u32x2*)d = (u32x2){rx[i][0], rx[i][1]}; *(u32x2*)(d + 8) = (u32x2){rx[i][2], rx[i][3]}; }
-      ((float*)(smem + DG_AR + buf * 2048))[tid] = ra;
+      ((float*)(smem + DG_AR + buf * 2048))[tid] = tid < 256 ? ra * 1.4426950408889634f : ra;
     };
     lds_barrier();
     {
@@ -996,6 +1013,9 @@
         xacc[st] = __builtin_amdgcn_mfma_f32_32x32x16_bf16(bfg, cfk, xacc[st], 0, 0, 0);
       }
     }
+    unsigned mkf[16], mkb[16];
+#pragma unroll
+    for (int i = 0; i < 16; ++i) { const int sx = lt * 32 + (i & 3) + 8 * (i >> 2) + 4 * hh; mkf[i] = sx <= l ? 0xffffffffu : 0u; mkb[i] = sx >= l ? 0xffffffffu : 0u; }
     for (int h8 = 0; h8 < 8; ++h8) {
       const int h = g * 8 + h8, buf = h8 & 1;
       if (h8 + 1 < 8) gload_head(h + 1);
@@ -1005,13 +1025,13 @@
       const float Pfl = Pf[l], Pbl = Pb[l];
       float* bw = (float*)(smem + DG_BW + wid * 512);
       const float PrefF = Pf[lt * 32], PrefB = Pb[lt * 32 + 31];
-      const float af = __expf(Pfl - PrefF), ab = __expf(Pbl - PrefB);
+      const float af = __builtin_amdgcn_exp2f(Pfl - PrefF), ab = __builtin_amdgcn_exp2f(Pbl - PrefB);
 #pragma unroll
       for (int r = 0; r < 2; ++r) {
         const int sx = lane + 64 * r;
         float bv = 0.f;
-        if (sx < lt * 32) bv = Df[sx] * __expf(PrefF - Pf[sx]);
-        else if (sx >= (lt + 1) * 32) bv = Db[sx] * __expf(PrefB - Pb[sx]);
+        if (sx < lt * 32) bv = Df[sx] * __builtin_amdgcn_exp2f(PrefF - Pf[sx]);
+        else if (sx >= (lt + 1) * 32) bv = Db[sx] * __builtin_amdgcn_exp2f(PrefB - Pb[sx]);
         bw[sx] = bv;
       }
       asm volatile("s_waitcnt lgkmcnt(0)" ::: "memory");
@@ -1029,8 +1049,8 @@
         } else {
 #pragma unroll
           for (int i = 0; i < 16; ++i) { const int sx = st * 32 + (i & 3) + 8 * (i >> 2) + 4 * hh;
-            const float wf = Df[sx] * __expf(Pfl - Pf[sx]), wb = Db[sx] * __expf(Pbl - Pb[sx]);
-            m[i] = xacc[st][i] * ((sx <= l ? wf : 0.f) + (sx >= l ? wb : 0.f)); }
+            const float wf = Df[sx] * __builtin_amdgcn_exp2f(Pfl - Pf[sx]), wb = Db[sx] * __builtin_amdgcn_exp2f(Pbl - Pb[sx]);
+            m[i] = xacc[st][i] * (__uint_as_float(__float_as_uint(wf) & mkf[i]) + __uint_as_float(__float_as_uint(wb) & mkb[i])); }
         }
 #pragma unroll
         for (int s2 = 0; s2 < 2; ++s2) {
@@ -1332,18 +1352,25 @@
 template <bool INT8>
 __device__ void quant_rows(const float* __restrict__ src, unsigned char* __restrict__ dstq, float* __restrict__ scl) {
   const int lane = phase_tid() & 63, wid = phase_tid() >> 6;
-  for (int e = blockIdx.x * 8 + wid; e < 16384; e += gridDim.x * 8) {
-    const float* r = src + (size_t)e * 1024 + lane * 4;
+  const int estride = gridDim.x * 8;
+  f32x4 nx[4];
+  { const int e0 = blockIdx.x * 8 + wid;
+    if (e0 < 16384) {
+#pragma unroll
+      for (int j = 0; j < 4; ++j) nx[j] = *(const f32x4*)(src + (size_t)e0 * 1024 + lane * 4 + j * 256); } }
+  for (int e = blockIdx.x * 8 + wid; e < 16384; e += estride) {
     f32x4 a[4];
 #pragma unroll
-    for (int j = 0; j < 4; ++j) a[j] = *(const f32x4*)(r + j * 256);
+    for (int j = 0; j < 4; ++j) a[j] = nx[j];
+    if (e + estride < 16384) {
+#pragma unroll
+      for (int j = 0; j < 4; ++j) nx[j] = *(const f32x4*)(src + (size_t)(e + estride) * 1024 + lane * 4 + j * 256); }
     float m = 0.f;
 #pragma unroll
     for (int j = 0; j < 4; ++j)
 #pragma unroll
       for (int k = 0; k < 4; ++k) m = fmaxf(m, fabsf(a[j][k]));
-#pragma unroll
-    for (int o = 32; o >= 1; o >>= 1) m = fmaxf(m, __shfl_xor(m, o));
+    m = wave_max(m);
     const float sc = m > 0.f ? m * (INT8 ? (1.f / 127.f) : (1.f / 240.f)) : 1.f;
     const float inv = 1.f / sc;
 #pragma unroll
@@ -1406,31 +1433,45 @@
       uq[2 * j + 1] = *(const u32x4*)(Us + (size_t)(ew[j] >> 16) * 128);
     }
   };
-  auto compute = [&](const u32x4 (&uq)[8], const u32x4& xq, float sxv, float (&pdv)[8]) {
+  const int eq = q < 4 ? q : 7 - q;
+  const bool b0 = (eq & 1) != 0, b1 = (eq & 2) != 0, b2 = q >= 4;
+  const int iq = (q >> 2) * 4 + eq;
+  auto compute = [&](const u32x4 (&uq)[8], const u32x4& xq, float sxv) -> float {
+    int d[8];
 #pragma unroll
     for (int i = 0; i < 8; ++i) {
-      int d = 0;
-#pragma unroll
-      for (int j = 0; j < 4; ++j) d = __builtin_amdgcn_sdot4((int)uq[i][j], (int)xq[j], d, false);
-      d += __builtin_amdgcn_update_dpp(0, d, 0xB1, 0xf, 0xf, true);
-      d += __builtin_amdgcn_update_dpp(0, d, 0x4E, 0xf, 0xf, true);
-      d += __builtin_amdgcn_update_dpp(0, d, 0x141, 0xf, 0xf, true);
-      pdv[i] = (float)d * sxv;
-    }
+      int a = 0;
+#pragma unroll
+      for (int j = 0; j < 4; ++j) a = __builtin_amdgcn_sdot4((int)uq[i][j], (int)xq[j], a, false);
+      d[i] = a;
+    }
+    int s1[4], s2[2];
+#pragma unroll
+    for (int j = 0; j < 4; ++j) {
+      int a = d[2 * j], b = d[2 * j + 1]; asm volatile("" : "+v"(a), "+v"(b));
+      const int keep = b0 ? b : a, give = b0 ? a : b;
+      s1[j] = keep + __builtin_amdgcn_update_dpp(0, give, 0xB1, 0xf, 0xf, true);
+    }
+#pragma unroll
+    for (int j = 0; j < 2; ++j) {
+      int a = s1[2 * j], b = s1[2 * j + 1]; asm volatile("" : "+v"(a), "+v"(b));
+      const int keep = b1 ? b : a, give = b1 ? a : b;
+      s2[j] = keep + __builtin_amdgcn_update_dpp(0, give, 0x4E, 0xf, 0xf, true);
+    }
+    int a = s2[0], b = s2[1]; asm volatile("" : "+v"(a), "+v"(b));
+    const int keep = b2 ? b : a, give = b2 ? a : b;
+    const int s3 = keep + __builtin_amdgcn_update_dpp(0, give, 0x141, 0xf, 0xf, true);
+    return (float)s3 * sxv;
   };
   auto step = [&](Ids& cur, Ids& nxt, Ids& nn, u32x4 (&P)[8], u32x4 (&Q)[8], u32x4 (&R)[8]) -> bool {
     const bool has1 = t + stride < TX;
     issue(R, nxt.e[0]);
     load_ids(nn, t + 2 * stride);
-    float pa[8], pb[8];
-    compute(P, cur.xq, cur.sx, pa);
+    const float pa = compute(P, cur.xq, cur.sx);
     issue(P, nxt.e[1]);
-    compute(Q, cur.xq, cur.sx, pb);
-    if (q == 0) {
-      bf16_t* dst = p.pd + ((size_t)slice * TX + t) * 128 + sg * 16;
-      *(u32x4*)dst = (u32x4){pk_bf16(pa[0], pa[1]), pk_bf16(pa[2], pa[3]), pk_bf16(pa[4], pa[5]), pk_bf16(pa[6], pa[7])};
-      *(u32x4*)(dst + 8) = (u32x4){pk_bf16(pb[0], pb[1]), pk_bf16(pb[2], pb[3]), pk_bf16(pb[4], pb[5]), pk_bf16(pb[6], pb[7])};
-    }
+    const float pb = compute(Q, cur.xq, cur.sx);
+    bf16_t* dst = p.pd + ((size_t)slice * TX + t) * 128 + sg * 16 + iq;
+    dst[0] = f2bf(pa); dst[8] = f2bf(pb);
     return has1;
   };
   Ids A, B, C;
@@ -1471,8 +1512,7 @@
       c[j] = g[j] * 0.5f * d * (1.f + erff(d * 0.70710678118654752f)) * p.sv[ev[j]];
       am = fmaxf(am, fabsf(c[j]));
     }
-#pragma unroll
-    for (int o = 16; o >= 1; o >>= 1) am = fmaxf(am, __shfl_xor(am, o));
+    am = swap16_max(row16_max(am));
     const float sc = am > 0.f ? am * (1.f / 240.f) : 1.f;
     const float inv = 1.f / sc;
     int w = __builtin_amdgcn_cvt_pk_fp8_f32(c[0] * inv, c[1] * inv, 0, false);
@@ -1509,14 +1549,19 @@
   const int stride = nr * 8;
   int t = rank * 8 + wid;
   if (t >= TX) return;
-  struct Ids { u32x4 e[2]; u32x2 a[4]; float sc; };
+  typedef int v8i_t __attribute__((ext_vector_type(8)));
+  struct Ids { u32x4 e[2]; };
+  struct Co { v8i_t av; float sc; };
   auto load_ids = [&](Ids& d, int tt) {
     tt = tt < TX ? tt : TX - 1;
     const unsigned short* ep = p.experts + (size_t)tt * 128 + sg * 16;
     d.e[0] = *(const u32x4*)ep; d.e[1] = *(const u32x4*)(ep + 8);
+  };
+  auto load_co = [&](Co& d, int tt) {
+    tt = tt < TX ? tt : TX - 1;
     const unsigned char* cp = p.cq + (size_t)tt * 128 + kg * 8;
 #pragma unroll
-    for (int ks = 0; ks < 4; ++ks) d.a[ks] = *(const u32x2*)(cp + ks * 32);
+    for (int ks = 0; ks < 4; ++ks) { const u32x2 w = *(const u32x2*)(cp + ks * 32); d.av[2 * ks] = (int)w[0]; d.av[2 * ks + 1] = (int)w[1]; }
     d.sc = p.csc[tt];
   };
   auto issue = [&](u32x4 (&vq)[8], const u32x4& ew) {
@@ -1532,61 +1577,51 @@
   };
   f32x4 acc[8];
   const int troff = ((lane & 15) >> 1) * 64 + (lane & 1) * 8;
-  auto consume = [&](int half, const Ids& d) {
-#pragma unroll
-    for (int k2 = 0; k2 < 2; ++k2) {
-      const u32x2 av = d.a[half * 2 + k2];
-      const long a = (long)(((unsigned long long)av[1] << 32) | (unsigned long long)av[0]);
-      const LAS char* blk = wb + (half * 8 + k2 * 4 + kg) * PV_BLK + troff;
-#pragma unroll
-      for (int nt = 0; nt < 8; ++nt) {
+  auto consume_all = [&](const Co& d) {
+    const v8i_t av = d.av;
+    int toff = troff;
+#pragma unroll
+    for (int nt = 0; nt < 8; ++nt) {
+      v8i_t bvv;
+#pragma unroll
+      for (int s = 0; s < 4; ++s) {
+        const LAS char* blk = wb + ((s >> 1) * 8 + (s & 1) * 4 + kg) * PV_BLK + toff;
         const v2i_t bv = __builtin_amdgcn_ds_read_tr8_b64_v2i32((LAS v2i_t*)(blk + (nt >> 2) * 512 + (nt & 3) * 16));
-        const long bl = (long)(((unsigned long long)(unsigned)bv[1] << 32) | (unsigned long long)(unsigned)bv[0]);
-        acc[nt] = __builtin_amdgcn_mfma_f32_16x16x32_fp8_fp8(a, bl, acc[nt], 0, 0, 0);
-      }
+        bvv[2 * s] = bv[0]; bvv[2 * s + 1] = bv[1];
+      }
+      acc[nt] = __builtin_amdgcn_mfma_scale_f32_16x16x128_f8f6f4(av, bvv, (f32x4){0.f, 0.f, 0.f, 0.f}, 0, 0, 0, 0x7f7f7f7f, 0, 0x7f7f7f7f);
+      if (nt >= 1 && nt + 2 < 8) asm volatile("" : "+v"(toff) : "v"(acc[nt - 1]));
     }
   };
+  Co ccur, cnxt;
   auto step = [&](Ids& cur, Ids& nxt, Ids& nn, u32x4 (&P)[8], u32x4 (&Q)[8], u32x4 (&R)[8]) -> bool {
     const bool has1 = t + stride < TX;
     issue(R, nxt.e[0]);
     load_ids(nn, t + 2 * stride);
-    const bf16_t* xp = p.h1 + (size_t)t * DM + slice * 128 + (lane & 7) * 16;
-    const u32x4 xa = *(const u32x4*)xp, xb = *(const u32x4*)(xp + 8);
-#pragma unroll
-    for (int nt = 0; nt < 8; ++nt) acc[nt] = (f32x4){0.f, 0.f, 0.f, 0.f};
+    load_co(cnxt, t + stride);
+    const unsigned xh = *(const unsigned*)(p.h1 + (size_t)t * DM + slice * 128 + lane * 2);
     commit(0, P);
-    consume(0, cur);
     issue(P, nxt.e[1]);
     commit(1, Q);
-    consume(1, cur);
+    consume_all(ccur);
     LAS float* yt = (LAS float*)(wb + 16 * PV_BLK);
     if (lane < 16) {
 #pragma unroll
       for (int nt = 0; nt < 8; ++nt) yt[nt * 16 + lane] = acc[nt][0];
     }
     asm volatile("s_waitcnt lgkmcnt(0)" ::: "memory");
-    if (lane < 8) {
-      float v[16];
-#pragma unroll
-      for (int j = 0; j < 4; ++j) { const f32x4 f = *(const LAS f32x4*)(yt + lane * 16 + j * 4); v[4 * j] = f[0]; v[4 * j + 1] = f[1]; v[4 * j + 2] = f[2]; v[4 * j + 3] = f[3]; }
-      float xs[16];
-#pragma unroll
-      for (int j = 0; j < 4; ++j) { xs[2 * j] = bflo(xa[j]); xs[2 * j + 1] = bfhi(xa[j]); xs[8 + 2 * j] = bflo(xb[j]); xs[8 + 2 * j + 1] = bfhi(xb[j]); }
-      bf16_t* dst = p.pre2 + (size_t)t * DM + slice * 128 + lane * 16;
-      u32x4 w0, w1;
-#pragma unroll
-      for (int j = 0; j < 4; ++j) {
-        w0[j] = pk_bf16(ALPHA * xs[2 * j] + cur.sc * v[2 * j], ALPHA * xs[2 * j + 1] + cur.sc * v[2 * j + 1]);
-        w1[j] = pk_bf16(ALPHA * xs[8 + 2 * j] + cur.sc * v[8 + 2 * j], ALPHA * xs[8 + 2 * j + 1] + cur.sc * v[8 + 2 * j + 1]);
-      }
-      *(u32x4*)dst = w0; *(u32x4*)(dst + 8) = w1;
-    }
+    {
+      const float y0 = yt[lane * 2], y1 = yt[lane * 2 + 1];
+      *(unsigned*)(p.pre2 + (size_t)t * DM + slice * 128 + lane * 2) = pk_bf16(ALPHA * bflo(xh) + ccur.sc * y0, ALPHA * bfhi(xh) + ccur.sc * y1);
+    }
+    ccur = cnxt;
     return has1;
   };
   Ids A, B, C;
   u32x4 X[8], Y[8], Z[8];
   load_ids(A, t);
   load_ids(B, t + stride);
+  load_co(ccur, t);
   issue(X, A.e[0]);
   issue(Y, A.e[1]);
   for (;;) {
@@ -1629,7 +1664,7 @@
       f32x4 o;
 #pragma unroll
       for (int j = 0; j < 4; ++j) o[j] = (v[c * 4 + j] - mu) * rstd * g[j] + bb[j];
-      *(f32x4*)(dst + c * 256 + lane * 4) = o;
+      __builtin_nontemporal_store(o, (f32x4*)(dst + c * 256 + lane * 4));
     }
   }
 }
@@ -1680,18 +1715,14 @@
     if (old + 1u == (gen + 1u) * nloc) {
       __builtin_amdgcn_fence(__ATOMIC_RELEASE, "agent");
       asm volatile("s_waitcnt vmcnt(0)" ::: "memory");
-      const unsigned og = xb_add(&bar[XB_TOP], 1u);
-      const unsigned tg = og / nx;
-      if (og + 1u == (tg + 1u) * nx) xb_add(&bar[XB_TOPGEN], 1u);
-      else XB_SPIN(xb_ld(&bar[XB_TOPGEN]) == tg, bar);
-      __builtin_amdgcn_fence(__ATOMIC_ACQUIRE, "agent");
-      xb_add(&bar[XB_XGEN(b.x)], 1u);
-      asm volatile("s_waitcnt vmcnt(0)" ::: "memory");
-    } else {
-      XB_SPIN(xb_ld(&bar[XB_XGEN(b.x)]) == gen, bar);
-      __builtin_amdgcn_fence(__ATOMIC_ACQUIRE, "agent");
-      asm volatile("s_waitcnt vmcnt(0)" ::: "memory");
-    }
+      (void)xb_add(&bar[XB_TOP], 1u);
+    }
+    const unsigned target = (gen + 1u) * nx;
+    { unsigned sp_ = 0u;
+      while (xb_ld(&bar[XB_TOP]) < target) { __builtin_amdgcn_s_sleep(4);
+        if ((++sp_ & 255u) == 0u) { if (xb_ld(&bar[XB_TMO])) break; if (sp_ > XB_SPIN_CAP) { atomicAdd(&bar[XB_TMO], 1u); break; } } } }
+    __builtin_amdgcn_fence(__ATOMIC_ACQUIRE, "agent");
+    asm volatile("s_waitcnt vmcnt(0)" ::: "memory");
   }
   __syncthreads();
 }
@@ -1717,8 +1748,8 @@
     dt_phase(p);
   } else if constexpr (PH == 3) {
     pg8::run(smem, p.cqn, p.WuqT, TX, 768, 384, pg8::EpiBf16S{p.q, 768, 1 << 30, nullptr, 0, 1 << 30, nullptr, 0});
-    pg8::run(smem, p.ckvn, p.WkT, TP, 512, 256, pg8::EpiBf16S{p.Kb, 512, 1 << 30, nullptr, 0, 1 << 30, nullptr, 0});
-    pg8::run(smem, p.WvT, p.ckvn, 512, TP, 256, pg8::EpiBf16S{p.vT, TP, 1 << 30, nullptr, 0, 1 << 30, nullptr, 0});
+    pg8::run(smem, p.ckvn, p.WkT, TP, 512, 256, pg8::EpiBf16S{p.Kb, 512, 1 << 30, nullptr, 0, 1 << 30, nullptr, 0}, 64);
+    pg8::run(smem, p.WvT, p.ckvn, 512, TP, 256, pg8::EpiBf16S{p.vT, TP, 1 << 30, nullptr, 0, 1 << 30, nullptr, 0}, 120);
   } else if constexpr (PH == 4) {
     attn_phase(p, smem);
   } else if constexpr (PH == 5) {
@@ -1757,7 +1788,9 @@
   }
   __syncthreads();
   XcdBarrier xb = xcd_barrier_post(p.bar, st);
-  run_phase<0>(p, smem); grid.sync();
+  run_phase<0>(p, smem);
+  if (gridDim.x == 0u) grid.sync();
+  xcd_barrier(xb);
   if (threadIdx.x == 0) {
     unsigned ok = (gridDim.x & 7u) == 0u ? 1u : 0u;
     for (unsigned j = 0; j < 16; ++j) { const unsigned c = xb_ld(&p.bar[j]); if (c != (j < 8 ? gridDim.x >> 3 : 0u)) ok = 0u; }
```

Result: faster. 2.767 ms (-4.4%).
